# Kernel optimization log

Hardware: AMD Instinct MI355X
Metric: run time of the kernel (lower is better)

Reference implementation:

```python
"""One layer of a hybrid diffusion / flow-matching backbone over latent tokens.

Inputs:
  x      (BATCH, SEQ, D_MODEL)      noisy latent tokens (flattened grid, row = t // GRID_W, col = t % GRID_W)
  c      (BATCH, D_MODEL)           per-sample conditioning vector (timestep + pooled condition)
  ctx    (BATCH, CTX_LEN, D_MODEL)  context tokens (un-noised prefix, no grid / no position)
  c_ctx  (D_MODEL,)                 learned constant modulation vector for context tokens
  + per-layer weights stacked along a leading DEPTH axis.
Output:
  (BATCH, SEQ, D_MODEL) latent stream after DEPTH layers.

Each layer: sandwich-RMSNorm + adaLN mixing sub-layer in which differential attention and
bidirectional gated linear attention (GLA) run in parallel from one combined input projection,
each branch is projected to D_MODEL, merged by per-channel sigmoid gates, then one output
projection; followed by a sandwich-RMSNorm + adaLN squared-ReLU MLP.
"""
import math
import jax, jax.numpy as jnp
from jax import lax
import numpy as np

D_MODEL = 1024
BATCH = 8
SEQ = 8192
DEPTH = 1

GRID_W = 64
CTX_LEN = 256
DA_HEADS = 8
DA_DH = 64
DA_DV = 2 * DA_DH
Q_BLOCK = 128
GLA_HEADS = 4
GLA_DK = D_MODEL // (2 * GLA_HEADS)
GLA_DV = D_MODEL // GLA_HEADS
GLA_GATE_RANK = 16
GLA_GATE_NORM = 16.0
GLA_CHUNK = 64
D_FF = 4 * D_MODEL
ROPE_THETA = 10000.0
ROPE_AXIS_DIM = DA_DH // 2
N_BRANCH = 2
N_MOD = 6
EPS = 1e-6
IN_WIDTHS = (DA_HEADS * 2 * DA_DH,
             DA_HEADS * 2 * DA_DH,
             DA_HEADS * DA_DV,
             GLA_HEADS * GLA_DK,
             GLA_HEADS * GLA_DK,
             GLA_HEADS * GLA_DV,
             2 * GLA_GATE_RANK,
             GLA_HEADS * GLA_DV,
             N_BRANCH * D_MODEL)
D_IN = sum(IN_WIDTHS)


def rms_norm(x, gain):
    xf = x.astype(jnp.float32)
    y = xf * lax.rsqrt(jnp.mean(xf * xf, axis=-1, keepdims=True) + EPS)
    return (y * gain.astype(jnp.float32)).astype(x.dtype)


def modulate(x, shift, scale):
    return x * (1.0 + scale) + shift


def axial_angles(T):
    rows = T // GRID_W
    r, col = jnp.meshgrid(jnp.arange(rows), jnp.arange(GRID_W), indexing='ij')
    inv = ROPE_THETA ** (-jnp.arange(0, ROPE_AXIS_DIM, 2, dtype=jnp.float32) / ROPE_AXIS_DIM)
    ang_r = r.reshape(-1, 1).astype(jnp.float32) * inv
    ang_c = col.reshape(-1, 1).astype(jnp.float32) * inv
    return ang_r, ang_c


def rotate_half_pairs(x, ang):
    cos = jnp.cos(ang)[:, None, None, :].astype(x.dtype)
    sin = jnp.sin(ang)[:, None, None, :].astype(x.dtype)
    x1, x2 = jnp.split(x, 2, axis=-1)
    return jnp.concatenate([x1 * cos - x2 * sin, x2 * cos + x1 * sin], axis=-1)


def axial_rope(x, ang_r, ang_c):
    return jnp.concatenate([rotate_half_pairs(x[..., :ROPE_AXIS_DIM], ang_r),
                            rotate_half_pairs(x[..., ROPE_AXIS_DIM:], ang_c)], axis=-1)


def diff_attend(q, k, v, lam):
    B, Tq = q.shape[:2]
    nblk = Tq // Q_BLOCK
    qb = q.reshape(B, nblk, Q_BLOCK, DA_HEADS, 2, DA_DH).swapaxes(0, 1)
    scale = DA_DH ** -0.5

    def block(qi):
        s = jnp.einsum('bqhcd,bkhcd->bhcqk', qi, k).astype(jnp.float32) * scale
        p = jax.nn.softmax(s, axis=-1)
        p = p[:, :, 0] - lam * p[:, :, 1]
        return jnp.einsum('bhqk,bkhe->bqhe', p.astype(v.dtype), v)

    o = lax.map(block, qb)
    return o.swapaxes(0, 1).reshape(B, Tq, DA_HEADS, DA_DV)


def gla_chunk_scan(q, k, v, g, state):
    B, H, T, _ = q.shape
    dv = v.shape[-1]
    n = T // GLA_CHUNK

    def chunks(a):
        return jnp.moveaxis(a.astype(jnp.float32).reshape(B, H, n, GLA_CHUNK, a.shape[-1]), 2, 0)

    tri = jnp.tril(jnp.ones((GLA_CHUNK, GLA_CHUNK), dtype=bool))[:, :, None]

    def step(S, inp):
        qc, kc, vc, gc = inp
        b = jnp.cumsum(gc, axis=2)
        o_inter = jnp.einsum('bhik,bhkv->bhiv', qc * jnp.exp(b), S)
        diff = b[:, :, :, None, :] - b[:, :, None, :, :]
        decay = jnp.where(tri, jnp.exp(jnp.where(tri, diff, 0.0)), 0.0)
        A = jnp.einsum('bhik,bhjk,bhijk->bhij', qc, kc, decay)
        o_intra = jnp.einsum('bhij,bhjv->bhiv', A, vc)
        b_last = b[:, :, -1:]
        S = jnp.exp(b_last)[:, :, 0, :, None] * S + jnp.einsum(
            'bhjk,bhjv->bhkv', kc * jnp.exp(b_last - b), vc)
        return S, o_inter + o_intra

    S, o = lax.scan(step, state.astype(jnp.float32), (chunks(q), chunks(k), chunks(v), chunks(g)))
    return jnp.moveaxis(o, 0, 2).reshape(B, H, T, dv), S


def gla_final_state(k, v, g):
    b = jnp.cumsum(g.astype(jnp.float32), axis=2)
    w = jnp.exp(b[:, :, -1:] - b)
    return jnp.einsum('bhtk,bhtv->bhkv', k.astype(jnp.float32) * w, v.astype(jnp.float32))


def flip_t(a):
    return jnp.flip(a, axis=2)


def gla_bidir(q, k, v, g_f, g_b, S_f, S_b):
    o_f, _ = gla_chunk_scan(q, k, v, g_f, S_f)
    o_b, _ = gla_chunk_scan(flip_t(q), flip_t(k), flip_t(v), flip_t(g_b), S_b)
    return o_f + flip_t(o_b)


def project(h, w_in, w_gate_up, b_gate_up):
    B, T = h.shape[:2]
    parts = jnp.split(h @ w_in, np.cumsum(IN_WIDTHS)[:-1].tolist(), axis=-1)
    da_q, da_k, da_v, gq, gk, gv, g_low, g_out, merge = parts
    da_q = da_q.reshape(B, T, DA_HEADS, 2, DA_DH)
    da_k = da_k.reshape(B, T, DA_HEADS, 2, DA_DH)
    da_v = da_v.reshape(B, T, DA_HEADS, DA_DV)

    def heads(a, d):
        return a.reshape(B, T, GLA_HEADS, d).transpose(0, 2, 1, 3)

    gq = heads(gq, GLA_DK) * (GLA_DK ** -0.5)
    gk = heads(gk, GLA_DK)
    gv = heads(gv, GLA_DV)
    gate = jnp.einsum('btzr,zrk->btzk', g_low.reshape(B, T, 2, GLA_GATE_RANK), w_gate_up) + b_gate_up
    gate = jax.nn.log_sigmoid(gate.astype(jnp.float32)) / GLA_GATE_NORM
    g_f = heads(gate[:, :, 0], GLA_DK)
    g_b = heads(gate[:, :, 1], GLA_DK)
    return da_q, da_k, da_v, gq, gk, gv, g_f, g_b, g_out, merge


def finish_and_merge(o_da, o_gla, g_out, merge, p, lam_init):
    B, T = o_da.shape[:2]
    y_da = (rms_norm(o_da, p['da_head_norm']) * (1.0 - lam_init)).reshape(B, T, DA_HEADS * DA_DV)
    o_gla = jnp.swapaxes(o_gla, 1, 2).astype(g_out.dtype)
    y_gla = (rms_norm(o_gla, p['gla_head_norm'])
             * jax.nn.silu(g_out.reshape(B, T, GLA_HEADS, GLA_DV))).reshape(B, T, GLA_HEADS * GLA_DV)
    gates = jax.nn.sigmoid(merge).reshape(B, T, N_BRANCH, D_MODEL)
    y = gates[:, :, 0] * (y_da @ p['w_branch_da']) + gates[:, :, 1] * (y_gla @ p['w_branch_gla'])
    return y @ p['w_out']


def sq_relu_mlp(h, w_ff1, w_ff2):
    return jnp.square(jax.nn.relu(h @ w_ff1)) @ w_ff2


def trunk_layer(x, ctx, mod_lat, mod_ctx, p, layer_idx, update_ctx):
    T = x.shape[1]
    lam_init = 0.8 - 0.6 * math.exp(-0.3 * layer_idx)
    f32 = jnp.float32
    lam = (jnp.exp(jnp.sum(p['lambda_q1'].astype(f32) * p['lambda_k1'].astype(f32)))
           - jnp.exp(jnp.sum(p['lambda_q2'].astype(f32) * p['lambda_k2'].astype(f32))) + lam_init)
    sh1, sc1, gt1, sh2, sc2, gt2 = jnp.split(mod_lat, N_MOD, axis=-1)
    csh1, csc1, cgt1, csh2, csc2, cgt2 = jnp.split(mod_ctx, N_MOD, axis=-1)

    h = modulate(rms_norm(x, p['pre_norm1']), sh1, sc1)
    hc = modulate(rms_norm(ctx, p['pre_norm1']), csh1, csc1)
    da_q, da_k, da_v, gq, gk, gv, g_f, g_b, g_out, merge = project(h, p['w_in'], p['w_gate_up'], p['b_gate_up'])
    cda_q, cda_k, cda_v, cgq, cgk, cgv, cg_f, cg_b, cg_out, cmerge = project(hc, p['w_in'], p['w_gate_up'], p['b_gate_up'])

    ang_r, ang_c = axial_angles(T)
    q_lat = axial_rope(da_q, ang_r, ang_c)
    k_lat = axial_rope(da_k, ang_r, ang_c)
    k_all = jnp.concatenate([k_lat, cda_k], axis=1)
    v_all = jnp.concatenate([da_v, cda_v], axis=1)
    o_da = diff_attend(q_lat, k_all, v_all, lam)

    S_f = gla_final_state(cgk, cgv, cg_f)
    S_b = gla_final_state(flip_t(cgk), flip_t(cgv), flip_t(cg_b))
    o_gla = gla_bidir(gq, gk, gv, g_f, g_b, S_f, S_b)

    y = finish_and_merge(o_da, o_gla, g_out, merge, p, lam_init)
    x_new = x + gt1 * rms_norm(y, p['post_norm1'])

    h2 = modulate(rms_norm(x_new, p['pre_norm2']), sh2, sc2)
    x_new = x_new + gt2 * rms_norm(sq_relu_mlp(h2, p['w_ff1'], p['w_ff2']), p['post_norm2'])

    if update_ctx:
        o_da_c = diff_attend(cda_q, cda_k, cda_v, lam)
        zero_state = jnp.zeros_like(S_f)
        o_gla_c = gla_bidir(cgq, cgk, cgv, cg_f, cg_b, zero_state, zero_state)
        yc = finish_and_merge(o_da_c, o_gla_c, cg_out, cmerge, p, lam_init)
        ctx = ctx + cgt1 * rms_norm(yc, p['post_norm1'])
        hc2 = modulate(rms_norm(ctx, p['pre_norm2']), csh2, csc2)
        ctx = ctx + cgt2 * rms_norm(sq_relu_mlp(hc2, p['w_ff1'], p['w_ff2']), p['post_norm2'])
    return x_new, ctx


def setup_inputs(seed: int = 0) -> dict:
    key = jax.random.key(seed)
    ks = jax.random.split(key, 26)
    D = D_MODEL
    nrm = jax.random.normal
    f32 = jnp.float32

    def gain(k, d):
        return 1.0 + 0.05 * nrm(k, (DEPTH, d), f32)

    return {
        'x': nrm(ks[0], (BATCH, SEQ, D), f32),
        'c': nrm(ks[1], (BATCH, D), f32),
        'ctx': nrm(ks[2], (BATCH, CTX_LEN, D), f32),
        'c_ctx': nrm(ks[3], (D,), f32),
        'w_mod': nrm(ks[4], (DEPTH, D, N_MOD * D), f32) * (0.5 * D ** -0.5),
        'b_mod': 0.01 * nrm(ks[5], (DEPTH, N_MOD * D), f32),
        'pre_norm1': gain(ks[6], D),
        'w_in': nrm(ks[7], (DEPTH, D, D_IN), f32) * D ** -0.5,
        'w_gate_up': nrm(ks[8], (DEPTH, 2, GLA_GATE_RANK, GLA_HEADS * GLA_DK), f32) * GLA_GATE_RANK ** -0.5,
        'b_gate_up': 0.1 * nrm(ks[9], (DEPTH, 2, GLA_HEADS * GLA_DK), f32),
        'lambda_q1': 0.1 * nrm(ks[10], (DEPTH, DA_DH), f32),
        'lambda_k1': 0.1 * nrm(ks[11], (DEPTH, DA_DH), f32),
        'lambda_q2': 0.1 * nrm(ks[12], (DEPTH, DA_DH), f32),
        'lambda_k2': 0.1 * nrm(ks[13], (DEPTH, DA_DH), f32),
        'da_head_norm': gain(ks[14], DA_DV),
        'gla_head_norm': gain(ks[15], GLA_DV),
        'w_branch_da': nrm(ks[16], (DEPTH, DA_HEADS * DA_DV, D), f32) * (DA_HEADS * DA_DV) ** -0.5,
        'w_branch_gla': nrm(ks[17], (DEPTH, GLA_HEADS * GLA_DV, D), f32) * (GLA_HEADS * GLA_DV) ** -0.5,
        'w_out': nrm(ks[18], (DEPTH, D, D), f32) * D ** -0.5,
        'post_norm1': gain(ks[19], D),
        'pre_norm2': gain(ks[20], D),
        'w_ff1': nrm(ks[21], (DEPTH, D, D_FF), f32) * D ** -0.5,
        'w_ff2': nrm(ks[22], (DEPTH, D_FF, D), f32) * D_FF ** -0.5,
        'post_norm2': gain(ks[23], D),
    }


def reference(x, c, ctx, c_ctx, w_mod, b_mod, pre_norm1, w_in, w_gate_up, b_gate_up,
              lambda_q1, lambda_k1, lambda_q2, lambda_k2, da_head_norm, gla_head_norm,
              w_branch_da, w_branch_gla, w_out, post_norm1, pre_norm2, w_ff1, w_ff2, post_norm2):
    for layer in range(DEPTH):
        mod_lat = (jax.nn.silu(c) @ w_mod[layer] + b_mod[layer])[:, None, :]
        mod_ctx = (jax.nn.silu(c_ctx) @ w_mod[layer] + b_mod[layer])[None, None, :]
        p = {
            'pre_norm1': pre_norm1[layer], 'w_in': w_in[layer],
            'w_gate_up': w_gate_up[layer], 'b_gate_up': b_gate_up[layer],
            'lambda_q1': lambda_q1[layer], 'lambda_k1': lambda_k1[layer],
            'lambda_q2': lambda_q2[layer], 'lambda_k2': lambda_k2[layer],
            'da_head_norm': da_head_norm[layer], 'gla_head_norm': gla_head_norm[layer],
            'w_branch_da': w_branch_da[layer], 'w_branch_gla': w_branch_gla[layer],
            'w_out': w_out[layer], 'post_norm1': post_norm1[layer],
            'pre_norm2': pre_norm2[layer], 'w_ff1': w_ff1[layer], 'w_ff2': w_ff2[layer],
            'post_norm2': post_norm2[layer],
        }
        x, ctx = trunk_layer(x, ctx, mod_lat, mod_ctx, p, layer, layer + 1 < DEPTH)
    return x
```

## Files before the change

### kernel.hip

```cpp
#include <hip/hip_runtime.h>
#include <hip/hip_cooperative_groups.h>
#include <cstdio>
namespace cg = cooperative_groups;

typedef unsigned short bf16_t;
typedef short bf16x8 __attribute__((ext_vector_type(8)));
typedef float f32x16 __attribute__((ext_vector_type(16)));
typedef float f32x4 __attribute__((ext_vector_type(4)));
typedef float f32x2 __attribute__((ext_vector_type(2)));
typedef __bf16 bf2_t __attribute__((ext_vector_type(2)));
typedef _Float16 h4_t __attribute__((ext_vector_type(4)));

#define DI __device__ __forceinline__
#define MFMA32(a, b, c) __builtin_amdgcn_mfma_f32_32x32x16_bf16((a), (b), (c), 0, 0, 0)

constexpr int NT = 512;
constexpr int TLAT = 8192, NB = 8, NLAT = 65536, NROW = 67584, TKV = 8448;
constexpr float EPS = 1e-6f;
constexpr size_t MiB = 1048576;
constexpr size_t OFF_WIN = 0;
constexpr size_t OFF_WDA = OFF_WIN + 8448ull * 1024 * 2;
constexpr size_t OFF_WGLA = OFF_WDA + 2 * MiB;
constexpr size_t OFF_WOUT = OFF_WGLA + 2 * MiB;
constexpr size_t OFF_WFF1 = OFF_WOUT + 2 * MiB;
constexpr size_t OFF_WFF2 = OFF_WFF1 + 8 * MiB;
constexpr size_t OFF_MODP = OFF_WFF2 + 8 * MiB;
constexpr size_t OFF_ROPE = OFF_MODP + 16ull * 9 * 6144 * 4;
constexpr size_t OFF_GLOW = OFF_ROPE + 16384;
constexpr size_t OFF_KMAX = OFF_GLOW + 67584ull * 32 * 4;
constexpr size_t OFF_BAR = OFF_KMAX + 1024;
constexpr size_t R_H = 64 * MiB;
constexpr size_t R_Q = R_H + 132 * MiB;
constexpr size_t R_K = R_Q + 128 * MiB;
constexpr size_t R_VT = R_K + 132 * MiB;
constexpr size_t R_GQ = R_VT + 132 * MiB;
constexpr size_t R_GK = R_GQ + 64 * MiB;
constexpr size_t R_GVT = R_GK + 66 * MiB;
constexpr size_t R_SG = R_GVT + 132 * MiB;
constexpr size_t WS_END = R_SG + 128 * MiB;
static_assert(OFF_BAR + 1024 <= R_H, "small region overflow");
static_assert(WS_END <= 1024 * MiB, "workspace overflow");
constexpr size_t R_BF = R_Q;
constexpr size_t R_BB = R_Q + 66 * MiB;
constexpr size_t R_OF = R_K + 4 * MiB;
constexpr size_t R_OB = R_VT;
constexpr size_t R_YGLA = R_GQ;
constexpr size_t R_Y = R_GVT;
constexpr size_t R_Y2 = R_SG;
constexpr size_t R_H2 = R_H;
constexpr size_t R_U = R_Q;
constexpr size_t R_Y3 = R_GVT;

struct Params {
    const float *x, *c, *ctx, *c_ctx, *w_mod, *b_mod, *pre_norm1, *w_in, *w_gate_up, *b_gate_up;
    const float *lq1, *lk1, *lq2, *lk2, *da_hn, *gla_hn, *w_bda, *w_bgla, *w_out, *post_norm1, *pre_norm2, *w_ff1, *w_ff2, *post_norm2;
    float* out;
    char* ws;
};

DI unsigned pk2(float a, float b) { f32x2 v = {a, b}; bf2_t r = __builtin_convertvector(v, bf2_t); return __builtin_bit_cast(unsigned, r); }
DI bf16_t bf1(float a) { __bf16 r = (__bf16)a; return __builtin_bit_cast(unsigned short, r); }
DI float bflo(unsigned v) { return __uint_as_float(v << 16); }
DI float bfhi(unsigned v) { return __uint_as_float(v & 0xffff0000u); }
DI float wave_sum(float v) {
#pragma unroll
    for (int o = 32; o >= 1; o >>= 1) v += __shfl_xor(v, o);
    return v;
}
DI int get_tid() { int t = threadIdx.x; asm volatile("" : "+v"(t)); return t; }
DI float sigmoidf_(float x) { return 1.0f / (1.0f + __expf(-x)); }

template <int MODE>
DI void repack(const float* __restrict__ src, int K, int Nsrc, bf16_t* __restrict__ dst, int Nd, long gtid, long gsz) {
    const long total = (long)Nd * (K / 8);
    for (long it = gtid; it < total; it += gsz) {
        const int n = (int)(it % Nd), kc = (int)(it / Nd);
        int col = n; bool valid = true;
        if (MODE == 1) { if (n < 5120) col = n; else if (n < 8192) col = n + 32; else if (n < 8224) col = n - 8192 + 5120; else valid = false; }
        float v[8];
#pragma unroll
        for (int j = 0; j < 8; ++j) v[j] = valid ? src[(size_t)(kc * 8 + j) * Nsrc + col] : 0.f;
        uint4 o; o.x = pk2(v[0], v[1]); o.y = pk2(v[2], v[3]); o.z = pk2(v[4], v[5]); o.w = pk2(v[6], v[7]);
        *(uint4*)(dst + (size_t)n * K + kc * 8) = o;
    }
}

DI void sincos_acc(float a, float& s, float& c) {
    const float q = rintf(a * 0.63661977236758134f);
    float r = fmaf(-q, 1.5703125f, a); r = fmaf(-q, 4.837512969970703125e-4f, r); r = fmaf(-q, 7.54978995489188216e-8f, r);
    const float r2 = r * r;
    const float sp = r + r * r2 * (-1.6666666666e-1f + r2 * (8.3333333333e-3f + r2 * (-1.98412698e-4f + r2 * 2.7557319e-6f)));
    const float cp = 1.0f + r2 * (-0.5f + r2 * (4.16666666667e-2f + r2 * (-1.38888888889e-3f + r2 * (2.48015873e-5f + r2 * -2.75573192e-7f))));
    const int qi = ((int)q) & 3;
    s = (qi == 0) ? sp : (qi == 1) ? cp : (qi == 2) ? -sp : -cp;
    c = (qi == 0) ? cp : (qi == 1) ? -sp : (qi == 2) ? -cp : sp;
}

DI void phase_prep(const Params& p, char* smem) {
    const int tid = get_tid();
    const long gsz = (long)gridDim.x * NT, gtid = (long)blockIdx.x * NT + tid;
    char* ws = p.ws;
    repack<1>(p.w_in, 1024, 8224, (bf16_t*)(ws + OFF_WIN), 8448, gtid, gsz);
    repack<0>(p.w_bda, 1024, 1024, (bf16_t*)(ws + OFF_WDA), 1024, gtid, gsz);
    repack<0>(p.w_bgla, 1024, 1024, (bf16_t*)(ws + OFF_WGLA), 1024, gtid, gsz);
    repack<0>(p.w_out, 1024, 1024, (bf16_t*)(ws + OFF_WOUT), 1024, gtid, gsz);
    repack<0>(p.w_ff1, 1024, 4096, (bf16_t*)(ws + OFF_WFF1), 4096, gtid, gsz);
    repack<0>(p.w_ff2, 4096, 1024, (bf16_t*)(ws + OFF_WFF2), 1024, gtid, gsz);
    if (gtid < 256) ((float*)(ws + OFF_KMAX))[gtid] = 0.f;
    if (gtid < 2048) {
        const int pos = (int)gtid >> 4, f = (int)gtid & 15;
        const float inv = exp2f(-(float)f * (13.287712379549449f / 16.0f));
        float s, c; sincos_acc((float)pos * inv, s, c);
        float* rt = (float*)(ws + OFF_ROPE);
        rt[gtid] = c; rt[2048 + gtid] = s;
    }
    float* sil = (float*)smem;
    float* modp = (float*)(ws + OFF_MODP);
    for (int item = blockIdx.x; item < 192; item += gridDim.x) {
        const int cb = item % 12, ks = item / 12;
        __syncthreads();
        for (int i = tid; i < 9 * 64; i += NT) {
            const int r = i >> 6, kk = i & 63;
            const float v = (r < 8) ? p.c[r * 1024 + ks * 64 + kk] : p.c_ctx[ks * 64 + kk];
            sil[i] = v * sigmoidf_(v);
        }
        __syncthreads();
        const int n = cb * 512 + tid;
        float acc[9];
#pragma unroll
        for (int r = 0; r < 9; ++r) acc[r] = 0.f;
        for (int kk = 0; kk < 64; ++kk) {
            const float w = p.w_mod[(size_t)(ks * 64 + kk) * 6144 + n];
#pragma unroll
            for (int r = 0; r < 9; ++r) acc[r] = fmaf(sil[r * 64 + kk], w, acc[r]);
        }
#pragma unroll
        for (int r = 0; r < 9; ++r) modp[(size_t)(ks * 9 + r) * 6144 + n] = acc[r];
    }
}

DI void load_mod(const Params& p, int r, int which, float* dst) {
    const float* modp = (const float*)(p.ws + OFF_MODP);
    for (int n = threadIdx.x; n < 1024; n += NT) {
        float a = p.b_mod[which * 1024 + n];
#pragma unroll
        for (int ks = 0; ks < 16; ++ks) a += modp[(size_t)(ks * 9 + r) * 6144 + which * 1024 + n];
        dst[n] = a;
    }
}

DI void phase_h(const Params& p, char* smem) {
    float* md = (float*)smem;
    const int tid = get_tid(), lane = tid & 63, w = tid >> 6;
    bf16_t* H = (bf16_t*)(p.ws + R_H);
    for (int tile = blockIdx.x; tile < 264; tile += gridDim.x) {
        const int r = tile < 256 ? (tile >> 5) : 8;
        __syncthreads();
        load_mod(p, r, 0, md); load_mod(p, r, 1, md + 1024);
        __syncthreads();
        for (int i = 0; i < 32; ++i) {
            const int row = tile * 256 + w * 32 + i;
            const float* src = row < NLAT ? p.x + (size_t)row * 1024 : p.ctx + (size_t)(row - NLAT) * 1024;
            f32x4 v[4]; float ss = 0.f;
#pragma unroll
            for (int j = 0; j < 4; ++j) { v[j] = *(const f32x4*)(src + lane * 4 + 256 * j); ss += v[j].x * v[j].x + v[j].y * v[j].y + v[j].z * v[j].z + v[j].w * v[j].w; }
            ss = wave_sum(ss);
            const float rs = rsqrtf(ss * (1.0f / 1024.0f) + EPS);
#pragma unroll
            for (int j = 0; j < 4; ++j) {
                const int col = lane * 4 + 256 * j;
                const f32x4 g = *(const f32x4*)(p.pre_norm1 + col);
                const f32x4 sh = *(const f32x4*)(md + col), sc = *(const f32x4*)(md + 1024 + col);
                const float o0 = v[j].x * rs * g.x * (1.f + sc.x) + sh.x, o1 = v[j].y * rs * g.y * (1.f + sc.y) + sh.y;
                const float o2 = v[j].z * rs * g.z * (1.f + sc.z) + sh.z, o3 = v[j].w * rs * g.w * (1.f + sc.w) + sh.w;
                uint2 o; o.x = pk2(o0, o1); o.y = pk2(o2, o3);
                *(uint2*)(H + (size_t)row * 1024 + col) = o;
            }
        }
    }
}

typedef __attribute__((address_space(3))) unsigned lds_u32;
DI lds_u32* to_lds(const void* p) { return (lds_u32*)(unsigned)(size_t)p; }
#define GLDS16(src, dst) __builtin_amdgcn_global_load_lds((const unsigned*)(src), to_lds(dst), 16, 0, 0)

template <bool SWAP, class Epi>
DI void gemm_tile(const bf16_t* A, int lda, const bf16_t* B, int ldb, int K, int m0, int n0, bool first, bool has_next, int nm0, int nn0, char* smem, Epi& epi) {
    const int tid = get_tid(), lane = tid & 63, w = tid >> 6, wm = w >> 2, wn = w & 3, l31 = lane & 31, hh = lane >> 5;
    f32x16 acc[4][2];
#pragma unroll
    for (int i = 0; i < 4; ++i)
#pragma unroll
        for (int j = 0; j < 2; ++j)
#pragma unroll
            for (int e = 0; e < 16; ++e) acc[i][j][e] = 0.f;
    const int srow = 8 * w + (lane >> 3), schunk = (lane & 7) ^ (4 * (w & 1) + (lane >> 4));
    const bf16_t* ga = A + (size_t)(m0 + srow) * lda + schunk * 8;
    const bf16_t* gb = B + (size_t)(n0 + srow) * ldb + schunk * 8;
    const bf16_t* nga = A + (size_t)(nm0 + srow) * lda + schunk * 8;
    const bf16_t* ngb = B + (size_t)(nn0 + srow) * ldb + schunk * 8;
    const int sw = (l31 >> 1) & 7;
    const int aofs = (128 * wm + l31) * 128, bofs = 32768 + (64 * wn + l31) * 128;
    char* sdst = smem + w * 1024;
#define GEMM_STAGE(pa, pb, buf, kt_) do { _Pragma("unroll") for (int i = 0; i < 4; ++i) { \
        GLDS16(pa + (size_t)i * 64 * lda + (kt_) * 64, sdst + (buf) * 65536 + i * 8192); \
        GLDS16(pb + (size_t)i * 64 * ldb + (kt_) * 64, sdst + (buf) * 65536 + 32768 + i * 8192); } } while (0)
    if (first) {
        GEMM_STAGE(ga, gb, 0, 0);
        asm volatile("s_waitcnt vmcnt(0)" ::: "memory");
        __syncthreads();
    }
    const int KT = K >> 6;
    for (int kt = 0; kt < KT; ++kt) {
        const int cur = kt & 1;
        if (kt + 1 < KT) GEMM_STAGE(ga, gb, cur ^ 1, kt + 1);
        else if (has_next) GEMM_STAGE(nga, ngb, cur ^ 1, 0);
        const char* sb = smem + cur * 65536;
#pragma unroll
        for (int ks = 0; ks < 4; ++ks) {
            const int co = ((2 * ks + hh) ^ sw) << 4;
            bf16x8 af[4], bf[2];
#pragma unroll
            for (int mi = 0; mi < 4; ++mi) af[mi] = *(const bf16x8*)(sb + aofs + mi * 4096 + co);
#pragma unroll
            for (int ni = 0; ni < 2; ++ni) bf[ni] = *(const bf16x8*)(sb + bofs + ni * 4096 + co);
#pragma unroll
            for (int mi = 0; mi < 4; ++mi)
#pragma unroll
                for (int ni = 0; ni < 2; ++ni) acc[mi][ni] = SWAP ? MFMA32(af[mi], bf[ni], acc[mi][ni]) : MFMA32(bf[ni], af[mi], acc[mi][ni]);
        }
        asm volatile("s_waitcnt vmcnt(0)" ::: "memory");
        __syncthreads();
    }
#undef GEMM_STAGE
#pragma unroll
    for (int mi = 0; mi < 4; ++mi)
#pragma unroll
        for (int ni = 0; ni < 2; ++ni) {
            if constexpr (SWAP) epi.vt(m0 + 128 * wm + 32 * mi + 4 * hh, n0 + 64 * wn + 32 * ni + l31, acc[mi][ni]);
            else epi(m0 + 128 * wm + 32 * mi + l31, n0 + 64 * wn + 32 * ni, acc[mi][ni], hh);
            asm volatile("" ::: "memory");
        }
}

DI void tile_map(int id, int MT, int NTl, int& mt, int& nt) {
    const int x = id & 7, local = id >> 3, mtx = MT >> 3;
    const int full = mtx >> 2, per = 4 * NTl;
    int patch = local / per, wv = local - patch * per, pm = 4;
    if (patch >= full) { patch = full; wv = local - full * per; pm = mtx - full * 4; }
    const int mo = wv % pm; nt = wv / pm;
    mt = (patch * 4 + mo) * 8 + x;
}

template <bool VSWAP, class Epi>
DI void gemm_phase_ex(const bf16_t* A, int lda, const bf16_t* B, int ldb, int K, int MT, int NTl, char* smem, Epi& epi, int bid, int nblk) {
    const int total = MT * NTl;
    bool first = true;
    for (int id = bid; id < total; id += nblk) {
        int mt, nt, mt2 = 0, nt2 = 0; tile_map(id, MT, NTl, mt, nt);
        const bool has_next = id + nblk < total;
        if (has_next) tile_map(id + nblk, MT, NTl, mt2, nt2);
        if constexpr (VSWAP) { if (Epi::is_vt(nt)) { gemm_tile<true>(A, lda, B, ldb, K, mt * 256, nt * 256, first, has_next, mt2 * 256, nt2 * 256, smem, epi); first = false; continue; } }
        gemm_tile<false>(A, lda, B, ldb, K, mt * 256, nt * 256, first, has_next, mt2 * 256, nt2 * 256, smem, epi);
        first = false;
    }
}
template <class Epi>
DI void gemm_phase(const bf16_t* A, int lda, const bf16_t* B, int ldb, int K, int MT, int NTl, char* smem, Epi& epi) {
    gemm_phase_ex<false>(A, lda, B, ldb, K, MT, NTl, smem, epi, blockIdx.x, gridDim.x);
}

DI float xhalf_max(float v) {
    typedef unsigned u32x2 __attribute__((ext_vector_type(2)));
    const unsigned u = __float_as_uint(v);
    const u32x2 r = __builtin_amdgcn_permlane32_swap(u, u, false, false);
    return fmaxf(__uint_as_float(r[0]), __uint_as_float(r[1]));
}
DI float xhalf_sum(float v) {
    typedef unsigned u32x2 __attribute__((ext_vector_type(2)));
    const unsigned u = __float_as_uint(v);
    const u32x2 r = __builtin_amdgcn_permlane32_swap(u, u, false, false);
    return __uint_as_float(r[0]) + __uint_as_float(r[1]);
}
struct EpiIn {
    bf16_t *Q, *Kk, *Vt, *gq, *gk, *gvT, *sg, *mg; float* glow; const float* rope; float* kmax;
    static DI bool is_vt(int nt) { return (nt >= 8 && nt < 12) || (nt >= 16 && nt < 20); }
    DI void vt(int row0, int col, const f32x16& v) const {
        int b, t;
        if (row0 < NLAT) { b = row0 >> 13; t = row0 & 8191; } else { const int r2 = row0 - NLAT; b = r2 >> 8; t = TLAT + (r2 & 255); }
        bf16_t* dst;
        if (col < 3072) { const int c = col - 2048; dst = Vt + (size_t)((b * 8 + (c >> 7)) * 128 + (c & 127)) * TKV + t; }
        else { const int c = col - 4096; dst = gvT + (size_t)((b * 4 + (c >> 8)) * 256 + (c & 255)) * TKV + t; }
#pragma unroll
        for (int g = 0; g < 4; ++g) { uint2 u; u.x = pk2(v[4 * g], v[4 * g + 1]); u.y = pk2(v[4 * g + 2], v[4 * g + 3]); *(uint2*)(dst + 8 * g) = u; }
    }
    DI void operator()(int row, int cb, const f32x16& v, int hh) const {
        if (cb >= 8224) return;
        const bool lat = row < NLAT;
        int b, t;
        if (lat) { b = row >> 13; t = row & 8191; } else { const int r2 = row - NLAT; b = r2 >> 8; t = TLAT + (r2 & 255); }
        if (cb < 2048) {
            const bool isq = cb < 1024;
            if (isq && !lat) return;
            const int c = cb & 1023, head = c >> 7, comp = (c >> 6) & 1, half = (c >> 5) & 1;
            float o[16];
            if (lat) {
                const int pos = half ? (t & 63) : (t >> 6);
                const float* cs = rope + pos * 16; const float* sn = rope + 2048 + pos * 16;
#pragma unroll
                for (int g = 0; g < 2; ++g) {
                    const f32x4 c4 = *(const f32x4*)(cs + 8 * g + 4 * hh), s4 = *(const f32x4*)(sn + 8 * g + 4 * hh);
#pragma unroll
                    for (int j = 0; j < 4; ++j) {
                        const float x1 = v[4 * g + j], x2 = v[4 * (g + 2) + j];
                        o[4 * g + j] = x1 * c4[j] - x2 * s4[j];
                        o[4 * (g + 2) + j] = x2 * c4[j] + x1 * s4[j];
                    }
                }
            } else {
#pragma unroll
                for (int e = 0; e < 16; ++e) o[e] = v[e];
            }
            if (!isq) {
                float ssq = 0.f;
#pragma unroll
                for (int e = 0; e < 16; ++e) ssq += o[e] * o[e];
                ssq = xhalf_sum(ssq);
#pragma unroll
                for (int of = 16; of >= 1; of >>= 1) ssq = fmaxf(ssq, __shfl_xor(ssq, of));
                if ((threadIdx.x & 63) == 0) atomicMax((unsigned*)(kmax + ((b * 8 + head) * 2 + comp) * 2 + half), __float_as_uint(ssq));
            }
            const float scl = isq ? 0.125f * 1.4426950408889634f : 1.0f;
            bf16_t* dst = isq ? Q + ((size_t)((b * 8 + head) * 2 + comp) * TLAT + t) * 64 : Kk + ((size_t)((b * 8 + head) * 2 + comp) * TKV + t) * 64;
#pragma unroll
            for (int g = 0; g < 4; ++g) {
                uint2 u; u.x = pk2(o[4 * g] * scl, o[4 * g + 1] * scl); u.y = pk2(o[4 * g + 2] * scl, o[4 * g + 3] * scl);
                *(uint2*)(dst + 32 * half + 8 * g + 4 * hh) = u;
            }
        } else if (cb < 3072) {
            const int c = cb - 2048, head = c >> 7, dv0 = c & 127;
            bf16_t* dst = Vt + (size_t)((b * 8 + head) * 128 + dv0) * TKV + t;
#pragma unroll
            for (int e = 0; e < 16; ++e) dst[(size_t)(8 * (e >> 2) + 4 * hh + (e & 3)) * TKV] = bf1(v[e]);
        } else if (cb < 4096) {
            const bool isq = cb < 3584;
            if (isq && !lat) return;
            const int c = (cb - 3072) & 511;
            const float scl = isq ? 0.08838834764831845f : 1.0f;
            bf16_t* dst = (isq ? gq : gk) + (size_t)row * 512 + c;
#pragma unroll
            for (int g = 0; g < 4; ++g) {
                uint2 u; u.x = pk2(v[4 * g] * scl, v[4 * g + 1] * scl); u.y = pk2(v[4 * g + 2] * scl, v[4 * g + 3] * scl);
                *(uint2*)(dst + 8 * g + 4 * hh) = u;
            }
        } else if (cb < 5120) {
            const int c = cb - 4096, head = c >> 8, dv0 = c & 255;
            bf16_t* dst = gvT + (size_t)((b * 4 + head) * 256 + dv0) * TKV + t;
#pragma unroll
            for (int e = 0; e < 16; ++e) dst[(size_t)(8 * (e >> 2) + 4 * hh + (e & 3)) * TKV] = bf1(v[e]);
        } else if (cb < 6144) {
            if (!lat) return;
            bf16_t* dst = sg + (size_t)row * 1024 + (cb - 5120);
#pragma unroll
            for (int g = 0; g < 4; ++g) {
                float s[4];
#pragma unroll
                for (int j = 0; j < 4; ++j) { const float xx = v[4 * g + j]; s[j] = xx * sigmoidf_(xx); }
                uint2 u; u.x = pk2(s[0], s[1]); u.y = pk2(s[2], s[3]);
                *(uint2*)(dst + 8 * g + 4 * hh) = u;
            }
        } else if (cb < 8192) {
            if (!lat) return;
            bf16_t* dst = mg + (size_t)row * 2048 + (cb - 6144);
#pragma unroll
            for (int g = 0; g < 4; ++g) {
                uint2 u; u.x = pk2(sigmoidf_(v[4 * g]), sigmoidf_(v[4 * g + 1])); u.y = pk2(sigmoidf_(v[4 * g + 2]), sigmoidf_(v[4 * g + 3]));
                *(uint2*)(dst + 8 * g + 4 * hh) = u;
            }
        } else {
            float* dst = glow + (size_t)row * 32;
#pragma unroll
            for (int g = 0; g < 4; ++g) { f32x4 u = {v[4 * g], v[4 * g + 1], v[4 * g + 2], v[4 * g + 3]}; *(f32x4*)(dst + 8 * g + 4 * hh) = u; }
        }
    }
};

struct EpiGate0 {
    bf16_t* mg;
    DI void operator()(int row, int cb, const f32x16& v, int hh) const {
#pragma unroll
        for (int g = 0; g < 4; ++g) {
            const int col = cb + 8 * g + 4 * hh;
            const uint2 m = *(const uint2*)(mg + (size_t)row * 2048 + col);
            uint2 u; u.x = pk2(v[4 * g] * bflo(m.x), v[4 * g + 1] * bfhi(m.x)); u.y = pk2(v[4 * g + 2] * bflo(m.y), v[4 * g + 3] * bfhi(m.y));
            *(uint2*)(mg + (size_t)row * 2048 + col) = u;
        }
    }
};
struct EpiGate1 {
    bf16_t* Y; const bf16_t* mg;
    DI void operator()(int row, int cb, const f32x16& v, int hh) const {
#pragma unroll
        for (int g = 0; g < 4; ++g) {
            const int col = cb + 8 * g + 4 * hh;
            const uint2 m = *(const uint2*)(mg + (size_t)row * 2048 + 1024 + col);
            const uint2 pr = *(const uint2*)(mg + (size_t)row * 2048 + col);
            uint2 u; u.x = pk2(bflo(pr.x) + v[4 * g] * bflo(m.x), bfhi(pr.x) + v[4 * g + 1] * bfhi(m.x));
            u.y = pk2(bflo(pr.y) + v[4 * g + 2] * bflo(m.y), bfhi(pr.y) + v[4 * g + 3] * bfhi(m.y));
            *(uint2*)(Y + (size_t)row * 1024 + col) = u;
        }
    }
};
template <int ACT>
struct EpiStore {
    bf16_t* O; int ldo;
    DI void operator()(int row, int cb, const f32x16& v, int hh) const {
#pragma unroll
        for (int g = 0; g < 4; ++g) {
            float s[4];
#pragma unroll
            for (int j = 0; j < 4; ++j) { float xx = v[4 * g + j]; if (ACT == 1) { xx = fmaxf(xx, 0.f); xx = xx * xx; } s[j] = xx; }
            uint2 u; u.x = pk2(s[0], s[1]); u.y = pk2(s[2], s[3]);
            *(uint2*)(O + (size_t)row * ldo + cb + 8 * g + 4 * hh) = u;
        }
    }
};

DI int kappa(int r) { return (r & ~12) | ((r & 4) << 1) | ((r & 8) >> 1); }

DI float max16(const f32x16& s) {
    const float a = fmaxf(fmaxf(fmaxf(s[0], s[1]), fmaxf(s[2], s[3])), fmaxf(fmaxf(s[4], s[5]), fmaxf(s[6], s[7])));
    const float b = fmaxf(fmaxf(fmaxf(s[8], s[9]), fmaxf(s[10], s[11])), fmaxf(fmaxf(s[12], s[13]), fmaxf(s[14], s[15])));
    return fmaxf(a, b);
}

template <bool FAST>
DI void attn_kloop(char* smem, char* sdst, const bf16_t* gk0, const bf16_t* gk1, const bf16_t* gv, int comp, int krow, int ksw, int vsw, int l31, int hh,
                   const bf16x8 (&qf)[4], f32x16 (&O)[4], float& m, float& l) {
#define ATT_STAGE(buf, kt_) do { _Pragma("unroll") for (int jj = 0; jj < 2; ++jj) { \
            GLDS16(gk0 + (size_t)((kt_) * 128 + 64 * jj) * 64, sdst + (buf) * 65536 + jj * 8192); \
            GLDS16(gk1 + (size_t)((kt_) * 128 + 64 * jj) * 64, sdst + (buf) * 65536 + 16384 + jj * 8192); } \
            _Pragma("unroll") for (int jj = 0; jj < 4; ++jj) GLDS16(gv + (size_t)(32 * jj) * TKV + (kt_) * 128, sdst + (buf) * 65536 + 32768 + jj * 8192); } while (0)
    ATT_STAGE(0, 0);
    asm volatile("s_waitcnt vmcnt(0)" ::: "memory");
    __syncthreads();
    f32x16 sinit;
#pragma unroll
    for (int e = 0; e < 16; ++e) sinit[e] = FAST ? -m : 0.f;
    constexpr int NKT = TKV / 128;
    for (int kt = 0; kt < NKT; ++kt) {
        const int cur = kt & 1;
        if (kt + 1 < NKT) ATT_STAGE(cur ^ 1, kt + 1);
        const char* sb = smem + cur * 65536;
        const char* skc = sb + comp * 16384;
        if (FAST) {
            bf16x8 kf[4];
#pragma unroll
            for (int ks = 0; ks < 4; ++ks) kf[ks] = *(const bf16x8*)(skc + krow * 128 + (((2 * ks + hh) ^ ksw) << 4));
            f32x16 Sn = MFMA32(kf[0], qf[0], sinit);
            Sn = MFMA32(kf[1], qf[1], Sn); Sn = MFMA32(kf[2], qf[2], Sn); Sn = MFMA32(kf[3], qf[3], Sn);
#pragma unroll
            for (int sub = 0; sub < 4; ++sub) {
                const f32x16 Sc = Sn;
                bf16x8 va[4], vb[4];
#pragma unroll
                for (int dt = 0; dt < 4; ++dt) {
                    const char* vr = sb + 32768 + (32 * dt + l31) * 256;
                    va[dt] = *(const bf16x8*)(vr + (((4 * sub + hh) ^ vsw) << 4));
                    vb[dt] = *(const bf16x8*)(vr + (((4 * sub + 2 + hh) ^ vsw) << 4));
                }
                if (sub < 3) {
#pragma unroll
                    for (int ks = 0; ks < 4; ++ks) kf[ks] = *(const bf16x8*)(skc + (32 * (sub + 1) + krow) * 128 + (((2 * ks + hh) ^ ksw) << 4));
                }
                __builtin_amdgcn_sched_barrier(0);
                float pv[16];
#pragma unroll
                for (int e = 0; e < 16; ++e) { pv[e] = __builtin_amdgcn_exp2f(Sc[e]); l += pv[e]; }
                typedef unsigned u32x4 __attribute__((ext_vector_type(4)));
                const u32x4 ua = {pk2(pv[0], pv[1]), pk2(pv[2], pv[3]), pk2(pv[4], pv[5]), pk2(pv[6], pv[7])};
                const u32x4 ub = {pk2(pv[8], pv[9]), pk2(pv[10], pv[11]), pk2(pv[12], pv[13]), pk2(pv[14], pv[15])};
                const bf16x8 pb0 = __builtin_bit_cast(bf16x8, ua), pb1 = __builtin_bit_cast(bf16x8, ub);
                if (sub < 3) {
                    O[0] = MFMA32(va[0], pb0, O[0]); Sn = MFMA32(kf[0], qf[0], sinit);
                    O[1] = MFMA32(va[1], pb0, O[1]); Sn = MFMA32(kf[1], qf[1], Sn);
                    O[2] = MFMA32(va[2], pb0, O[2]); Sn = MFMA32(kf[2], qf[2], Sn);
                    O[3] = MFMA32(va[3], pb0, O[3]); Sn = MFMA32(kf[3], qf[3], Sn);
                } else {
                    O[0] = MFMA32(va[0], pb0, O[0]); O[1] = MFMA32(va[1], pb0, O[1]); O[2] = MFMA32(va[2], pb0, O[2]); O[3] = MFMA32(va[3], pb0, O[3]);
                }
                O[0] = MFMA32(vb[0], pb1, O[0]); O[1] = MFMA32(vb[1], pb1, O[1]); O[2] = MFMA32(vb[2], pb1, O[2]); O[3] = MFMA32(vb[3], pb1, O[3]);
            }
        } else {
        f32x16 S[4];
#pragma unroll
        for (int sub = 0; sub < 4; ++sub) {
#pragma unroll
            for (int ks = 0; ks < 4; ++ks) {
                const bf16x8 kf = *(const bf16x8*)(skc + (32 * sub + krow) * 128 + (((2 * ks + hh) ^ ksw) << 4));
                S[sub] = MFMA32(kf, qf[ks], ks == 0 ? sinit : S[sub]);
            }
        }
        {
            float mt = fmaxf(fmaxf(max16(S[0]), max16(S[1])), fmaxf(max16(S[2]), max16(S[3])));
            mt = xhalf_max(mt);
            if (__any(mt > m + 8.0f)) {
                const float mn = fmaxf(m, mt);
                const float al = __builtin_amdgcn_exp2f(m - mn);
                l *= al;
#pragma unroll
                for (int d = 0; d < 4; ++d)
#pragma unroll
                    for (int e = 0; e < 16; ++e) O[d][e] *= al;
                m = mn;
            }
        }
#pragma unroll
        for (int sub = 0; sub < 4; ++sub) {
            float pv[16];
#pragma unroll
            for (int e = 0; e < 16; ++e) { pv[e] = __builtin_amdgcn_exp2f(S[sub][e] - m); l += pv[e]; }
            typedef unsigned u32x4 __attribute__((ext_vector_type(4)));
            const u32x4 ua = {pk2(pv[0], pv[1]), pk2(pv[2], pv[3]), pk2(pv[4], pv[5]), pk2(pv[6], pv[7])};
            const u32x4 ub = {pk2(pv[8], pv[9]), pk2(pv[10], pv[11]), pk2(pv[12], pv[13]), pk2(pv[14], pv[15])};
            const bf16x8 pb0 = __builtin_bit_cast(bf16x8, ua), pb1 = __builtin_bit_cast(bf16x8, ub);
#pragma unroll
            for (int dt = 0; dt < 4; ++dt) {
                const char* vr = sb + 32768 + (32 * dt + l31) * 256;
                const bf16x8 v0 = *(const bf16x8*)(vr + (((4 * sub + hh) ^ vsw) << 4));
                const bf16x8 v1 = *(const bf16x8*)(vr + (((4 * sub + 2 + hh) ^ vsw) << 4));
                O[dt] = MFMA32(v0, pb0, O[dt]);
                O[dt] = MFMA32(v1, pb1, O[dt]);
            }
        }
        }
        asm volatile("s_waitcnt vmcnt(0)" ::: "memory");
        __syncthreads();
    }
#undef ATT_STAGE
}

DI void phase_attn(const Params& p, char* smem) {
    const int tid = get_tid(), lane = tid & 63, w = tid >> 6, l31 = lane & 31, hh = lane >> 5;
    const int g = w >> 1, comp = w & 1;
    const bf16_t* Q = (const bf16_t*)(p.ws + R_Q);
    const bf16_t* Kk = (const bf16_t*)(p.ws + R_K);
    const bf16_t* Vt = (const bf16_t*)(p.ws + R_VT);
    const float* kmax = (const float*)(p.ws + OFF_KMAX);
    bf16_t* YDA = (bf16_t*)(p.ws + R_H);
    float d1 = 0.f, d2 = 0.f;
    for (int i = 0; i < 64; ++i) { d1 += p.lq1[i] * p.lk1[i]; d2 += p.lq2[i] * p.lk2[i]; }
    const float lam = __expf(d1) - __expf(d2) + 0.2f;
    const int krs = 8 * w + (lane >> 3), kcs = (lane & 7) ^ (4 * (w & 1) + (lane >> 4));
    const int vrs = 4 * w + (lane >> 4), vcs = (lane & 15) ^ ((4 * w + (lane >> 4)) & 15);
    const int krow = kappa(l31);
    const int ksw = (krow >> 1) & 7, vsw = l31 & 15;
    float* xbuf = (float*)smem + g * 4096;
    char* sdst = smem + w * 1024;
    for (int id = blockIdx.x; id < 4096; id += gridDim.x) {
        const int x = id & 7, j = id >> 3, bh = (j >> 6) * 8 + x, qt = j & 63;
        const int b = bh >> 3, h = bh & 7;
        const bf16_t* qp = Q + ((size_t)(bh * 2 + comp) * TLAT + qt * 128 + g * 32 + l31) * 64 + hh * 8;
        bf16x8 qf[4];
#pragma unroll
        for (int ks = 0; ks < 4; ++ks) qf[ks] = *(const bf16x8*)(qp + ks * 16);
        float qn = 0.f;
#pragma unroll
        for (int ks = 0; ks < 4; ++ks)
#pragma unroll
            for (int e = 0; e < 8; ++e) { const float qv = __uint_as_float(((unsigned)(unsigned short)qf[ks][e]) << 16); qn += qv * qv; }
        qn = xhalf_sum(qn);
        const float kb = sqrtf(kmax[(bh * 2 + comp) * 2] + kmax[(bh * 2 + comp) * 2 + 1]);
        const float mb = sqrtf(qn) * kb * 1.01f + 1e-3f;
        const bf16_t* gk0 = Kk + ((size_t)(bh * 2 + 0) * TKV + krs) * 64 + kcs * 8;
        const bf16_t* gk1 = gk0 + (size_t)TKV * 64;
        const bf16_t* gv = Vt + ((size_t)bh * 128 + vrs) * TKV + vcs * 8;
        f32x16 O[4];
#pragma unroll
        for (int d = 0; d < 4; ++d)
#pragma unroll
            for (int e = 0; e < 16; ++e) O[d][e] = 0.f;
        float m, l = 0.f;
        const int slow = __syncthreads_or(!(mb <= 60.0f));
        if (!slow) { m = mb; attn_kloop<true>(smem, sdst, gk0, gk1, gv, comp, krow, ksw, vsw, l31, hh, qf, O, m, l); }
        else { m = -INFINITY; attn_kloop<false>(smem, sdst, gk0, gk1, gv, comp, krow, ksw, vsw, l31, hh, qf, O, m, l); }
        l = xhalf_sum(l);
        if (comp == 1) {
            const float i1 = lam / l;
#pragma unroll
            for (int d = 0; d < 4; ++d)
#pragma unroll
                for (int e = 0; e < 16; ++e) xbuf[(d * 16 + e) * 64 + lane] = O[d][e] * i1;
        }
        __syncthreads();
        if (comp == 0) {
            const float i0 = 1.0f / l;
            float ss = 0.f;
#pragma unroll
            for (int d = 0; d < 4; ++d)
#pragma unroll
                for (int e = 0; e < 16; ++e) { const float o = O[d][e] * i0 - xbuf[(d * 16 + e) * 64 + lane]; O[d][e] = o; ss += o * o; }
            ss = xhalf_sum(ss);
            const float rs = rsqrtf(ss * (1.0f / 128.0f) + EPS) * 0.8f;
            const int t = qt * 128 + g * 32 + l31;
            bf16_t* dst = YDA + ((size_t)b * TLAT + t) * 1024 + h * 128;
#pragma unroll
            for (int d = 0; d < 4; ++d)
#pragma unroll
                for (int gg = 0; gg < 4; ++gg) {
                    const int dv = 32 * d + 8 * gg + 4 * hh;
                    const f32x4 hn = *(const f32x4*)(p.da_hn + dv);
                    uint2 u; u.x = pk2(O[d][4 * gg] * rs * hn.x, O[d][4 * gg + 1] * rs * hn.y); u.y = pk2(O[d][4 * gg + 2] * rs * hn.z, O[d][4 * gg + 3] * rs * hn.w);
                    *(uint2*)(dst + dv) = u;
                }
        }
    }
}

DI void phase_gate(const Params& p, char* smem) {
    const int tid = get_tid();
    const float* glow = (const float*)(p.ws + OFF_GLOW);
    float* sg = (float*)smem;
    float wf[16], wb[16];
#pragma unroll
    for (int r = 0; r < 16; ++r) { wf[r] = p.w_gate_up[(size_t)r * 512 + tid]; wb[r] = p.w_gate_up[(size_t)(16 + r) * 512 + tid]; }
    const float biasf = p.b_gate_up[tid], biasb = p.b_gate_up[512 + tid];
    _Float16* BF = (_Float16*)(p.ws + R_BF);
    _Float16* BB = (_Float16*)(p.ws + R_BB);
    for (int ch = blockIdx.x; ch < 1056; ch += gridDim.x) {
        __syncthreads();
        *(f32x4*)(sg + tid * 4) = *(const f32x4*)(glow + (size_t)ch * 2048 + tid * 4);
        __syncthreads();
        float run = 0.f;
#pragma unroll 4
        for (int i = 0; i < 64; ++i) {
            const float* gl = sg + i * 32;
            float a = biasf;
#pragma unroll
            for (int r = 0; r < 16; ++r) a = fmaf(gl[r], wf[r], a);
            const float ls = fminf(a, 0.f) - __logf(1.0f + __expf(-fabsf(a)));
            run += ls * (1.0f / 16.0f);
            BF[(size_t)(ch * 64 + i) * 512 + tid] = (_Float16)run;
        }
        run = 0.f;
#pragma unroll 4
        for (int i = 63; i >= 0; --i) {
            const float* gl = sg + i * 32 + 16;
            float a = biasb;
#pragma unroll
            for (int r = 0; r < 16; ++r) a = fmaf(gl[r], wb[r], a);
            const float ls = fminf(a, 0.f) - __logf(1.0f + __expf(-fabsf(a)));
            run += ls * (1.0f / 16.0f);
            BB[(size_t)(ch * 64 + i) * 512 + tid] = (_Float16)run;
        }
    }
}

struct GlaRegs { uint2 k[2][2], q[2][2], bb[2][2], bl[2][2]; uint4 v[4]; };

DI void phase_gla(const Params& p, char* smem) {
    const int tid = get_tid(), lane = tid & 63, w = tid >> 6, l31 = lane & 31, hh = lane >> 5;
    const int unit = blockIdx.x, dir = unit & 1, bh = unit >> 1, b = bh >> 2, h = bh & 3;
    const bf16_t* gq = (const bf16_t*)(p.ws + R_GQ);
    const bf16_t* gk = (const bf16_t*)(p.ws + R_GK);
    const bf16_t* gvT = (const bf16_t*)(p.ws + R_GVT) + (size_t)bh * 256 * TKV;
    const _Float16* B16 = (const _Float16*)(p.ws + (dir ? R_BB : R_BF));
    bf16_t* Oo = (bf16_t*)(p.ws + (dir ? R_OB : R_OF));
    char* sQt = smem;
    char* sKt = smem + 16384;
    char* sKh = smem + 32768;
    char* sVT = smem + 49152;
    char* sA = smem + 81920;
    float* sD = (float*)(smem + 90112);
    f32x16 S[4];
#pragma unroll
    for (int k = 0; k < 4; ++k)
#pragma unroll
        for (int e = 0; e < 16; ++e) S[k][e] = 0.f;
    const int sw = (l31 >> 1) & 7;
    GlaRegs R;
    auto chunk_info = [&](int step, int& rowbase, int& tcol, bool& emit) {
        if (step < 4) { const int cc = dir ? 3 - step : step; rowbase = NLAT + b * 256 + cc * 64; tcol = TLAT + cc * 64; emit = false; }
        else { const int cc = dir ? 127 - (step - 4) : step - 4; rowbase = b * TLAT + cc * 64; tcol = cc * 64; emit = true; }
    };
    auto load_chunk = [&](int step) {
        int rowbase, tcol; bool emit; chunk_info(step, rowbase, tcol, emit);
        const int rl = rowbase + (dir ? 0 : 63);
#pragma unroll
        for (int i = 0; i < 2; ++i) {
            const int item = tid + NT * i, tok = item >> 4, c = item & 15, d0 = 16 * (c >> 1) + 4 * (c & 1);
            const size_t ro = (size_t)(rowbase + tok) * 512 + h * 128 + d0;
            R.k[i][0] = *(const uint2*)(gk + ro); R.k[i][1] = *(const uint2*)(gk + ro + 8);
            if (emit) { R.q[i][0] = *(const uint2*)(gq + ro); R.q[i][1] = *(const uint2*)(gq + ro + 8); }
            else { R.q[i][0] = make_uint2(0, 0); R.q[i][1] = make_uint2(0, 0); }
            R.bb[i][0] = *(const uint2*)(B16 + ro); R.bb[i][1] = *(const uint2*)(B16 + ro + 8);
            const size_t rlo = (size_t)rl * 512 + h * 128 + d0;
            R.bl[i][0] = *(const uint2*)(B16 + rlo); R.bl[i][1] = *(const uint2*)(B16 + rlo + 8);
        }
#pragma unroll
        for (int i = 0; i < 4; ++i) R.v[i] = *(const uint4*)(gvT + (size_t)((tid >> 3) + 64 * i) * TKV + tcol + (tid & 7) * 8);
    };
    auto stage_chunk = [&]() {
#pragma unroll
        for (int i = 0; i < 2; ++i) {
            const int item = tid + NT * i, tok = item >> 4, c = item & 15, d0 = 16 * (c >> 1) + 4 * (c & 1);
            float qo[8], ko[8];
#pragma unroll
            for (int g = 0; g < 2; ++g) {
                const h4_t bv = __builtin_bit_cast(h4_t, R.bb[i][g]), lv = __builtin_bit_cast(h4_t, R.bl[i][g]);
                const float kk[4] = {bflo(R.k[i][g].x), bfhi(R.k[i][g].x), bflo(R.k[i][g].y), bfhi(R.k[i][g].y)};
                const float qq[4] = {bflo(R.q[i][g].x), bfhi(R.q[i][g].x), bflo(R.q[i][g].y), bfhi(R.q[i][g].y)};
#pragma unroll
                for (int j = 0; j < 4; ++j) {
                    const float bb = (float)bv[j], bl = (float)lv[j];
                    qo[4 * g + j] = qq[j] * __expf(bb);
                    ko[4 * g + j] = kk[j] * __expf(-bb);
                    const float kh = kk[j] * __expf(bl - bb);
                    const int dk = d0 + 8 * g + j;
                    *(bf16_t*)(sKh + dk * 128 + ((((tok >> 3) ^ ((dk >> 1) & 7))) << 4) + (tok & 7) * 2) = bf1(kh);
                    if (tok == 0) sD[dk] = __expf(bl);
                }
            }
            const int po = tok * 256 + ((c ^ (tok & 15)) << 4);
            uint4 uq, uk;
            uq.x = pk2(qo[0], qo[1]); uq.y = pk2(qo[2], qo[3]); uq.z = pk2(qo[4], qo[5]); uq.w = pk2(qo[6], qo[7]);
            uk.x = pk2(ko[0], ko[1]); uk.y = pk2(ko[2], ko[3]); uk.z = pk2(ko[4], ko[5]); uk.w = pk2(ko[6], ko[7]);
            *(uint4*)(sQt + po) = uq; *(uint4*)(sKt + po) = uk;
        }
#pragma unroll
        for (int i = 0; i < 4; ++i) {
            const int row = (tid >> 3) + 64 * i, scn = tid & 7;
            *(uint4*)(sVT + row * 128 + ((scn ^ ((row >> 1) & 7)) << 4)) = R.v[i];
        }
    };
    load_chunk(0);
    for (int step = 0; step < 132; ++step) {
        int rowbase, tcol; bool emit; chunk_info(step, rowbase, tcol, emit);
        stage_chunk();
        __syncthreads();
        if (step + 1 < 132) load_chunk(step + 1);
        const int dvb = 32 * w;
        if (emit) {
            if (w < 4) {
                const int ti = w >> 1, tj = w & 1;
                f32x16 a;
#pragma unroll
                for (int e = 0; e < 16; ++e) a[e] = 0.f;
                const bool dead = dir ? (tj < ti) : (tj > ti);
                if (!dead) {
#pragma unroll
                    for (int ks = 0; ks < 8; ++ks) {
                        const int ri = 32 * ti + l31, rj = 32 * tj + l31, c = 2 * ks + hh;
                        const bf16x8 af = *(const bf16x8*)(sQt + ri * 256 + ((c ^ (ri & 15)) << 4));
                        const bf16x8 bf = *(const bf16x8*)(sKt + rj * 256 + ((c ^ (rj & 15)) << 4));
                        a = MFMA32(af, bf, a);
                    }
                }
                const int jj = 32 * tj + l31;
#pragma unroll
                for (int e = 0; e < 16; ++e) {
                    const int ii = 32 * ti + (e & 3) + 8 * (e >> 2) + 4 * hh;
                    const bool keep = dir ? (jj >= ii) : (jj <= ii);
                    *(bf16_t*)(sA + ii * 128 + ((((jj >> 3) ^ ((ii >> 1) & 7))) << 4) + (jj & 7) * 2) = bf1(keep ? a[e] : 0.f);
                }
            }
            f32x16 o[2];
#pragma unroll
            for (int mt = 0; mt < 2; ++mt)
#pragma unroll
                for (int e = 0; e < 16; ++e) o[mt][e] = 0.f;
#pragma unroll
            for (int kt = 0; kt < 4; ++kt)
#pragma unroll
                for (int s = 0; s < 2; ++s) {
                    typedef unsigned u32x4 __attribute__((ext_vector_type(4)));
                    u32x4 pu = {pk2(S[kt][8 * s], S[kt][8 * s + 1]), pk2(S[kt][8 * s + 2], S[kt][8 * s + 3]), pk2(S[kt][8 * s + 4], S[kt][8 * s + 5]), pk2(S[kt][8 * s + 6], S[kt][8 * s + 7])};
                    const bf16x8 sf = __builtin_bit_cast(bf16x8, pu);
#pragma unroll
                    for (int mt = 0; mt < 2; ++mt) {
                        const int ri = 32 * mt + l31, c = 4 * kt + 2 * s + hh;
                        const bf16x8 af = *(const bf16x8*)(sQt + ri * 256 + ((c ^ (ri & 15)) << 4));
                        o[mt] = MFMA32(af, sf, o[mt]);
                    }
                }
            __syncthreads();
#pragma unroll
            for (int s2 = 0; s2 < 4; ++s2) {
                const int c = 2 * s2 + hh;
                const bf16x8 vf = *(const bf16x8*)(sVT + (dvb + l31) * 128 + ((c ^ sw) << 4));
#pragma unroll
                for (int mt = 0; mt < 2; ++mt) {
                    const bf16x8 af = *(const bf16x8*)(sA + (32 * mt + l31) * 128 + ((c ^ sw) << 4));
                    o[mt] = MFMA32(af, vf, o[mt]);
                }
            }
            bf16_t* od = Oo + (size_t)rowbase * 1024 + h * 256 + dvb + l31;
#pragma unroll
            for (int mt = 0; mt < 2; ++mt)
#pragma unroll
                for (int e = 0; e < 16; ++e) od[(size_t)(32 * mt + (e & 3) + 8 * (e >> 2) + 4 * hh) * 1024] = bf1(o[mt][e]);
        }
#pragma unroll
        for (int kt = 0; kt < 4; ++kt)
#pragma unroll
            for (int g4 = 0; g4 < 4; ++g4) {
                const f32x4 dd = *(const f32x4*)(sD + 32 * kt + 8 * g4 + 4 * hh);
#pragma unroll
                for (int jq = 0; jq < 4; ++jq) S[kt][4 * g4 + jq] *= dd[jq];
            }
#pragma unroll
        for (int s2 = 0; s2 < 4; ++s2) {
            const int c = 2 * s2 + hh;
            const bf16x8 vf = *(const bf16x8*)(sVT + (dvb + l31) * 128 + ((c ^ sw) << 4));
#pragma unroll
            for (int kt = 0; kt < 4; ++kt) {
                const bf16x8 af = *(const bf16x8*)(sKh + (32 * kt + l31) * 128 + ((c ^ sw) << 4));
                S[kt] = MFMA32(af, vf, S[kt]);
            }
        }
        __syncthreads();
    }
}

DI void phase_combine(const Params& p) {
    const int tid = get_tid(), lane = tid & 63, w = tid >> 6;
    const bf16_t* OF = (const bf16_t*)(p.ws + R_OF);
    const bf16_t* OB = (const bf16_t*)(p.ws + R_OB);
    const bf16_t* SG = (const bf16_t*)(p.ws + R_SG);
    bf16_t* Y = (bf16_t*)(p.ws + R_YGLA);
    for (int row = blockIdx.x * 8 + w; row < NLAT; row += gridDim.x * 8) {
        const size_t o = (size_t)row * 1024 + lane * 16;
        const uint4 a0 = *(const uint4*)(OF + o), a1 = *(const uint4*)(OF + o + 8);
        const uint4 b0 = *(const uint4*)(OB + o), b1 = *(const uint4*)(OB + o + 8);
        const uint4 g0 = *(const uint4*)(SG + o), g1 = *(const uint4*)(SG + o + 8);
        const unsigned au[8] = {a0.x, a0.y, a0.z, a0.w, a1.x, a1.y, a1.z, a1.w};
        const unsigned bu[8] = {b0.x, b0.y, b0.z, b0.w, b1.x, b1.y, b1.z, b1.w};
        const unsigned gu[8] = {g0.x, g0.y, g0.z, g0.w, g1.x, g1.y, g1.z, g1.w};
        float v[16]; float ss = 0.f;
#pragma unroll
        for (int e = 0; e < 8; ++e) { v[2 * e] = bflo(au[e]) + bflo(bu[e]); v[2 * e + 1] = bfhi(au[e]) + bfhi(bu[e]); ss += v[2 * e] * v[2 * e] + v[2 * e + 1] * v[2 * e + 1]; }
#pragma unroll
        for (int of = 8; of >= 1; of >>= 1) ss += __shfl_xor(ss, of);
        const float rs = rsqrtf(ss * (1.0f / 256.0f) + EPS);
        const float* gn = p.gla_hn + ((lane * 16) & 255);
        unsigned ou[8];
#pragma unroll
        for (int e = 0; e < 8; ++e) ou[e] = pk2(v[2 * e] * rs * gn[2 * e] * bflo(gu[e]), v[2 * e + 1] * rs * gn[2 * e + 1] * bfhi(gu[e]));
        *(uint4*)(Y + o) = make_uint4(ou[0], ou[1], ou[2], ou[3]);
        *(uint4*)(Y + o + 8) = make_uint4(ou[4], ou[5], ou[6], ou[7]);
    }
}

template <int MODE>
DI void phase_rows(const Params& p, char* smem) {
    float* md = (float*)smem;
    const int tid = get_tid(), lane = tid & 63, w = tid >> 6;
    const bf16_t* Yin = (const bf16_t*)(p.ws + (MODE == 0 ? R_Y2 : R_Y3));
    bf16_t* H2 = (bf16_t*)(p.ws + R_H2);
    const float* pn = MODE == 0 ? p.post_norm1 : p.post_norm2;
    for (int tile = blockIdx.x; tile < 256; tile += gridDim.x) {
        const int r = tile >> 5;
        __syncthreads();
        if (MODE == 0) { load_mod(p, r, 2, md); load_mod(p, r, 3, md + 1024); load_mod(p, r, 4, md + 2048); }
        else load_mod(p, r, 5, md);
        __syncthreads();
        for (int i = 0; i < 32; ++i) {
            const int row = tile * 256 + w * 32 + i;
            float y[16]; float ss = 0.f;
#pragma unroll
            for (int j = 0; j < 4; ++j) {
                const uint2 u = *(const uint2*)(Yin + (size_t)row * 1024 + lane * 4 + 256 * j);
                y[4 * j] = bflo(u.x); y[4 * j + 1] = bfhi(u.x); y[4 * j + 2] = bflo(u.y); y[4 * j + 3] = bfhi(u.y);
                ss += y[4 * j] * y[4 * j] + y[4 * j + 1] * y[4 * j + 1] + y[4 * j + 2] * y[4 * j + 2] + y[4 * j + 3] * y[4 * j + 3];
            }
            ss = wave_sum(ss);
            const float rs = rsqrtf(ss * (1.0f / 1024.0f) + EPS);
            float xn[16]; float s2 = 0.f;
#pragma unroll
            for (int j = 0; j < 4; ++j) {
                const int col = lane * 4 + 256 * j;
                const float* xs = (MODE == 0 ? p.x : (const float*)p.out) + (size_t)row * 1024 + col;
                const f32x4 xv = *(const f32x4*)xs, g = *(const f32x4*)(pn + col), gt = *(const f32x4*)(md + col);
#pragma unroll
                for (int e = 0; e < 4; ++e) { xn[4 * j + e] = xv[e] + gt[e] * (y[4 * j + e] * rs * g[e]); s2 += xn[4 * j + e] * xn[4 * j + e]; }
                f32x4 ov = {xn[4 * j], xn[4 * j + 1], xn[4 * j + 2], xn[4 * j + 3]};
                *(f32x4*)(p.out + (size_t)row * 1024 + col) = ov;
            }
            if (MODE == 0) {
                s2 = wave_sum(s2);
                const float rs2 = rsqrtf(s2 * (1.0f / 1024.0f) + EPS);
#pragma unroll
                for (int j = 0; j < 4; ++j) {
                    const int col = lane * 4 + 256 * j;
                    const f32x4 g = *(const f32x4*)(p.pre_norm2 + col), sh = *(const f32x4*)(md + 1024 + col), sc = *(const f32x4*)(md + 2048 + col);
                    float o[4];
#pragma unroll
                    for (int e = 0; e < 4; ++e) o[e] = xn[4 * j + e] * rs2 * g[e] * (1.f + sc[e]) + sh[e];
                    uint2 u; u.x = pk2(o[0], o[1]); u.y = pk2(o[2], o[3]);
                    *(uint2*)(H2 + (size_t)row * 1024 + col) = u;
                }
            }
        }
    }
}

DI void gsync(unsigned* bar, unsigned& epoch) {
    __syncthreads();
    epoch += gridDim.x;
    if (threadIdx.x == 0) {
        __threadfence();
        atomicAdd(bar, 1u);
        while (__hip_atomic_load(bar, __ATOMIC_RELAXED, __HIP_MEMORY_SCOPE_AGENT) < epoch) __builtin_amdgcn_s_sleep(1);
        __threadfence();
    }
    __syncthreads();
}

__global__ void __launch_bounds__(NT) fwd_megakernel(Params p) {
    __shared__ __attribute__((aligned(16))) char smem[131072];
    cg::grid_group grid = cg::this_grid();
    char* ws = p.ws;
    unsigned* bar = (unsigned*)(ws + OFF_BAR);
    unsigned epoch = 0;
    phase_prep(p, smem);
    grid.sync();
    phase_h(p, smem);
    gsync(bar, epoch);
    {
        EpiIn e; e.Q = (bf16_t*)(ws + R_Q); e.Kk = (bf16_t*)(ws + R_K); e.Vt = (bf16_t*)(ws + R_VT); e.gq = (bf16_t*)(ws + R_GQ); e.gk = (bf16_t*)(ws + R_GK);
        e.gvT = (bf16_t*)(ws + R_GVT); e.sg = (bf16_t*)(ws + R_SG); e.mg = (bf16_t*)p.out; e.glow = (float*)(ws + OFF_GLOW); e.rope = (const float*)(ws + OFF_ROPE); e.kmax = (float*)(ws + OFF_KMAX);
        gemm_phase_ex<true>((const bf16_t*)(ws + R_H), 1024, (const bf16_t*)(ws + OFF_WIN), 1024, 1024, 264, 33, smem, e, blockIdx.x, gridDim.x);
    }
    gsync(bar, epoch);
    phase_attn(p, smem);
    gsync(bar, epoch);
    phase_gate(p, smem);
    gsync(bar, epoch);
    if (blockIdx.x < 64) phase_gla(p, smem);
    else {
        EpiGate0 e0; e0.mg = (bf16_t*)p.out;
        gemm_phase_ex<false>((const bf16_t*)(ws + R_H), 1024, (const bf16_t*)(ws + OFF_WDA), 1024, 1024, 256, 4, smem, e0, blockIdx.x - 64, gridDim.x - 64);
    }
    gsync(bar, epoch);
    phase_combine(p);
    gsync(bar, epoch);
    {
        EpiGate1 e1; e1.Y = (bf16_t*)(ws + R_Y); e1.mg = (const bf16_t*)p.out;
        gemm_phase((const bf16_t*)(ws + R_YGLA), 1024, (const bf16_t*)(ws + OFF_WGLA), 1024, 1024, 256, 4, smem, e1);
    }
    gsync(bar, epoch);
    {
        EpiStore<0> e; e.O = (bf16_t*)(ws + R_Y2); e.ldo = 1024;
        gemm_phase((const bf16_t*)(ws + R_Y), 1024, (const bf16_t*)(ws + OFF_WOUT), 1024, 1024, 256, 4, smem, e);
    }
    gsync(bar, epoch);
    phase_rows<0>(p, smem);
    gsync(bar, epoch);
    {
        EpiStore<1> e; e.O = (bf16_t*)(ws + R_U); e.ldo = 4096;
        gemm_phase((const bf16_t*)(ws + R_H2), 1024, (const bf16_t*)(ws + OFF_WFF1), 1024, 1024, 256, 16, smem, e);
    }
    gsync(bar, epoch);
    {
        EpiStore<0> e; e.O = (bf16_t*)(ws + R_Y3); e.ldo = 1024;
        gemm_phase((const bf16_t*)(ws + R_U), 4096, (const bf16_t*)(ws + OFF_WFF2), 4096, 4096, 256, 4, smem, e);
    }
    gsync(bar, epoch);
    phase_rows<1>(p, smem);
}

extern "C" void kernel_launch(void* const* d_in, const int* in_sizes, int n_in, void* d_out, int out_size, void* d_ws, size_t ws_size, hipStream_t stream) {
    static int grid_blocks = 0;
    if (!grid_blocks) {
        int dev = 0, cus = 0, per_cu = 0;
        hipGetDevice(&dev);
        hipDeviceGetAttribute(&cus, hipDeviceAttributeMultiprocessorCount, dev);
        hipOccupancyMaxActiveBlocksPerMultiprocessor(&per_cu, fwd_megakernel, NT, 0);
        if (per_cu < 1) per_cu = 1;
        grid_blocks = cus * per_cu;
        if (grid_blocks > 256) grid_blocks = 256;
    }
    Params p{};
    const float* const* in = (const float* const*)d_in;
    p.x = in[0]; p.c = in[1]; p.ctx = in[2]; p.c_ctx = in[3]; p.w_mod = in[4]; p.b_mod = in[5]; p.pre_norm1 = in[6]; p.w_in = in[7];
    p.w_gate_up = in[8]; p.b_gate_up = in[9]; p.lq1 = in[10]; p.lk1 = in[11]; p.lq2 = in[12]; p.lk2 = in[13]; p.da_hn = in[14]; p.gla_hn = in[15];
    p.w_bda = in[16]; p.w_bgla = in[17]; p.w_out = in[18]; p.post_norm1 = in[19]; p.pre_norm2 = in[20]; p.w_ff1 = in[21]; p.w_ff2 = in[22]; p.post_norm2 = in[23];
    p.out = (float*)d_out; p.ws = (char*)d_ws;
    hipMemsetAsync((char*)d_ws + OFF_BAR, 0, 256, stream);
    void* args[] = {&p};
    hipError_t e = hipLaunchCooperativeKernel((void*)fwd_megakernel, dim3(grid_blocks), dim3(NT), args, 0, stream);
    if (e != hipSuccess) fprintf(stderr, "cooperative launch failed: %s (grid %d)\n", hipGetErrorString(e), grid_blocks);
}
```

Baseline: 8.662 ms.

## Fuse post-attention GEMM chain per row panel and switch GEMM to 16x16 MFMA

Several unrelated changes land together. The post-combine stages (GLA branch projection, output projection, rows norm, FF1, FF2, final rows) now run per 256-row panel inside one block, which removes five grid-wide barriers and keeps intermediates local. The GEMM tile switches from 32x32x16 to 16x16x32 MFMA with a new epilogue layout, and V-transposed stores are handled only through the swapped-tile path. Repacking of the later weights moves into the idle blocks of the GLA phase, and phase_h now processes two rows per wave. Smaller edits reorder V-fragment loads in attention with a sched barrier, add a custom tile map for the context rows, and move the combine output buffer. The per-panel schedule risks load imbalance, since 256 panels of uneven work are spread over the grid.

```diff
diff --git a/kernel.hip b/kernel.hip
--- a/kernel.hip
+++ b/kernel.hip
@@ -44,7 +44,7 @@
 constexpr size_t R_BB = R_Q + 66 * MiB;
 constexpr size_t R_OF = R_K + 4 * MiB;
 constexpr size_t R_OB = R_VT;
-constexpr size_t R_YGLA = R_GQ;
+constexpr size_t R_YGLA = R_SG;
 constexpr size_t R_Y = R_GVT;
 constexpr size_t R_Y2 = R_SG;
 constexpr size_t R_H2 = R_H;
@@ -102,10 +102,6 @@
     char* ws = p.ws;
     repack<1>(p.w_in, 1024, 8224, (bf16_t*)(ws + OFF_WIN), 8448, gtid, gsz);
     repack<0>(p.w_bda, 1024, 1024, (bf16_t*)(ws + OFF_WDA), 1024, gtid, gsz);
-    repack<0>(p.w_bgla, 1024, 1024, (bf16_t*)(ws + OFF_WGLA), 1024, gtid, gsz);
-    repack<0>(p.w_out, 1024, 1024, (bf16_t*)(ws + OFF_WOUT), 1024, gtid, gsz);
-    repack<0>(p.w_ff1, 1024, 4096, (bf16_t*)(ws + OFF_WFF1), 4096, gtid, gsz);
-    repack<0>(p.w_ff2, 4096, 1024, (bf16_t*)(ws + OFF_WFF2), 1024, gtid, gsz);
     if (gtid < 256) ((float*)(ws + OFF_KMAX))[gtid] = 0.f;
     if (gtid < 2048) {
         const int pos = (int)gtid >> 4, f = (int)gtid & 15;
@@ -149,58 +145,70 @@
     }
 }
 
+DI void h_row2(const Params& p, const float* md, bf16_t* H, int rowA, int rowB, int lane) {
+    const float* sa = rowA < NLAT ? p.x + (size_t)rowA * 1024 : p.ctx + (size_t)(rowA - NLAT) * 1024;
+    const float* sbp = rowB < NLAT ? p.x + (size_t)rowB * 1024 : p.ctx + (size_t)(rowB - NLAT) * 1024;
+    f32x4 va[4], vb[4]; float sa2 = 0.f, sb2 = 0.f;
+#pragma unroll
+    for (int j = 0; j < 4; ++j) { va[j] = *(const f32x4*)(sa + lane * 4 + 256 * j); vb[j] = *(const f32x4*)(sbp + lane * 4 + 256 * j); }
+#pragma unroll
+    for (int j = 0; j < 4; ++j) {
+        sa2 += va[j].x * va[j].x + va[j].y * va[j].y + va[j].z * va[j].z + va[j].w * va[j].w;
+        sb2 += vb[j].x * vb[j].x + vb[j].y * vb[j].y + vb[j].z * vb[j].z + vb[j].w * vb[j].w;
+    }
+    sa2 = wave_sum(sa2); sb2 = wave_sum(sb2);
+    const float ra = rsqrtf(sa2 * (1.0f / 1024.0f) + EPS), rb = rsqrtf(sb2 * (1.0f / 1024.0f) + EPS);
+#pragma unroll
+    for (int j = 0; j < 4; ++j) {
+        const int col = lane * 4 + 256 * j;
+        const f32x4 g = *(const f32x4*)(p.pre_norm1 + col);
+        const f32x4 sh = *(const f32x4*)(md + col), sc = *(const f32x4*)(md + 1024 + col);
+        float oa[4], ob[4];
+#pragma unroll
+        for (int e = 0; e < 4; ++e) { const float gm = g[e] * (1.f + sc[e]); oa[e] = va[j][e] * ra * gm + sh[e]; ob[e] = vb[j][e] * rb * gm + sh[e]; }
+        uint2 o; o.x = pk2(oa[0], oa[1]); o.y = pk2(oa[2], oa[3]);
+        *(uint2*)(H + (size_t)rowA * 1024 + col) = o;
+        o.x = pk2(ob[0], ob[1]); o.y = pk2(ob[2], ob[3]);
+        *(uint2*)(H + (size_t)rowB * 1024 + col) = o;
+    }
+}
+
 DI void phase_h(const Params& p, char* smem) {
     float* md = (float*)smem;
     const int tid = get_tid(), lane = tid & 63, w = tid >> 6;
     bf16_t* H = (bf16_t*)(p.ws + R_H);
-    for (int tile = blockIdx.x; tile < 264; tile += gridDim.x) {
-        const int r = tile < 256 ? (tile >> 5) : 8;
-        __syncthreads();
-        load_mod(p, r, 0, md); load_mod(p, r, 1, md + 1024);
-        __syncthreads();
-        for (int i = 0; i < 32; ++i) {
-            const int row = tile * 256 + w * 32 + i;
-            const float* src = row < NLAT ? p.x + (size_t)row * 1024 : p.ctx + (size_t)(row - NLAT) * 1024;
-            f32x4 v[4]; float ss = 0.f;
-#pragma unroll
-            for (int j = 0; j < 4; ++j) { v[j] = *(const f32x4*)(src + lane * 4 + 256 * j); ss += v[j].x * v[j].x + v[j].y * v[j].y + v[j].z * v[j].z + v[j].w * v[j].w; }
-            ss = wave_sum(ss);
-            const float rs = rsqrtf(ss * (1.0f / 1024.0f) + EPS);
-#pragma unroll
-            for (int j = 0; j < 4; ++j) {
-                const int col = lane * 4 + 256 * j;
-                const f32x4 g = *(const f32x4*)(p.pre_norm1 + col);
-                const f32x4 sh = *(const f32x4*)(md + col), sc = *(const f32x4*)(md + 1024 + col);
-                const float o0 = v[j].x * rs * g.x * (1.f + sc.x) + sh.x, o1 = v[j].y * rs * g.y * (1.f + sc.y) + sh.y;
-                const float o2 = v[j].z * rs * g.z * (1.f + sc.z) + sh.z, o3 = v[j].w * rs * g.w * (1.f + sc.w) + sh.w;
-                uint2 o; o.x = pk2(o0, o1); o.y = pk2(o2, o3);
-                *(uint2*)(H + (size_t)row * 1024 + col) = o;
-            }
-        }
-    }
+    for (int tile = blockIdx.x; tile < 256; tile += gridDim.x) {
+        __syncthreads();
+        load_mod(p, tile >> 5, 0, md); load_mod(p, tile >> 5, 1, md + 1024);
+        __syncthreads();
+        for (int i = 0; i < 16; ++i) h_row2(p, md, H, tile * 256 + w * 32 + i, tile * 256 + w * 32 + 16 + i, lane);
+    }
+    __syncthreads();
+    load_mod(p, 8, 0, md); load_mod(p, 8, 1, md + 1024);
+    __syncthreads();
+    for (int r2 = blockIdx.x * 8 + w; r2 < 1024; r2 += gridDim.x * 8) h_row2(p, md, H, NLAT + 2 * r2, NLAT + 2 * r2 + 1, lane);
 }
 
 typedef __attribute__((address_space(3))) unsigned lds_u32;
 DI lds_u32* to_lds(const void* p) { return (lds_u32*)(unsigned)(size_t)p; }
 #define GLDS16(src, dst) __builtin_amdgcn_global_load_lds((const unsigned*)(src), to_lds(dst), 16, 0, 0)
 
+#define MFMA16(a, b, c) __builtin_amdgcn_mfma_f32_16x16x32_bf16((a), (b), (c), 0, 0, 0)
 template <bool SWAP, class Epi>
 DI void gemm_tile(const bf16_t* A, int lda, const bf16_t* B, int ldb, int K, int m0, int n0, bool first, bool has_next, int nm0, int nn0, char* smem, Epi& epi) {
-    const int tid = get_tid(), lane = tid & 63, w = tid >> 6, wm = w >> 2, wn = w & 3, l31 = lane & 31, hh = lane >> 5;
-    f32x16 acc[4][2];
-#pragma unroll
-    for (int i = 0; i < 4; ++i)
-#pragma unroll
-        for (int j = 0; j < 2; ++j)
-#pragma unroll
-            for (int e = 0; e < 16; ++e) acc[i][j][e] = 0.f;
+    const int tid = get_tid(), lane = tid & 63, w = tid >> 6, wm = w >> 2, wn = w & 3, l15 = lane & 15, q = lane >> 4;
+    f32x4 acc[8][4];
+#pragma unroll
+    for (int i = 0; i < 8; ++i)
+#pragma unroll
+        for (int j = 0; j < 4; ++j) acc[i][j] = (f32x4){0.f, 0.f, 0.f, 0.f};
     const int srow = 8 * w + (lane >> 3), schunk = (lane & 7) ^ (4 * (w & 1) + (lane >> 4));
     const bf16_t* ga = A + (size_t)(m0 + srow) * lda + schunk * 8;
     const bf16_t* gb = B + (size_t)(n0 + srow) * ldb + schunk * 8;
     const bf16_t* nga = A + (size_t)(nm0 + srow) * lda + schunk * 8;
     const bf16_t* ngb = B + (size_t)(nn0 + srow) * ldb + schunk * 8;
-    const int sw = (l31 >> 1) & 7;
-    const int aofs = (128 * wm + l31) * 128, bofs = 32768 + (64 * wn + l31) * 128;
+    const int sw = (l15 >> 1) & 7;
+    const int aofs = (128 * wm + l15) * 128, bofs = 32768 + (64 * wn + l15) * 128;
     char* sdst = smem + w * 1024;
 #define GEMM_STAGE(pa, pb, buf, kt_) do { _Pragma("unroll") for (int i = 0; i < 4; ++i) { \
         GLDS16(pa + (size_t)i * 64 * lda + (kt_) * 64, sdst + (buf) * 65536 + i * 8192); \
@@ -217,30 +225,30 @@
         else if (has_next) GEMM_STAGE(nga, ngb, cur ^ 1, 0);
         const char* sb = smem + cur * 65536;
 #pragma unroll
-        for (int ks = 0; ks < 4; ++ks) {
-            const int co = ((2 * ks + hh) ^ sw) << 4;
-            bf16x8 af[4], bf[2];
-#pragma unroll
-            for (int mi = 0; mi < 4; ++mi) af[mi] = *(const bf16x8*)(sb + aofs + mi * 4096 + co);
-#pragma unroll
-            for (int ni = 0; ni < 2; ++ni) bf[ni] = *(const bf16x8*)(sb + bofs + ni * 4096 + co);
-#pragma unroll
-            for (int mi = 0; mi < 4; ++mi)
-#pragma unroll
-                for (int ni = 0; ni < 2; ++ni) acc[mi][ni] = SWAP ? MFMA32(af[mi], bf[ni], acc[mi][ni]) : MFMA32(bf[ni], af[mi], acc[mi][ni]);
+        for (int kk = 0; kk < 2; ++kk) {
+            const int co = ((4 * kk + q) ^ sw) << 4;
+            bf16x8 af[8], bf[4];
+#pragma unroll
+            for (int mi = 0; mi < 8; ++mi) af[mi] = *(const bf16x8*)(sb + aofs + mi * 2048 + co);
+#pragma unroll
+            for (int ni = 0; ni < 4; ++ni) bf[ni] = *(const bf16x8*)(sb + bofs + ni * 2048 + co);
+#pragma unroll
+            for (int mi = 0; mi < 8; ++mi)
+#pragma unroll
+                for (int ni = 0; ni < 4; ++ni) acc[mi][ni] = SWAP ? MFMA16(af[mi], bf[ni], acc[mi][ni]) : MFMA16(bf[ni], af[mi], acc[mi][ni]);
         }
         asm volatile("s_waitcnt vmcnt(0)" ::: "memory");
         __syncthreads();
     }
 #undef GEMM_STAGE
 #pragma unroll
-    for (int mi = 0; mi < 4; ++mi)
-#pragma unroll
-        for (int ni = 0; ni < 2; ++ni) {
-            if constexpr (SWAP) epi.vt(m0 + 128 * wm + 32 * mi + 4 * hh, n0 + 64 * wn + 32 * ni + l31, acc[mi][ni]);
-            else epi(m0 + 128 * wm + 32 * mi + l31, n0 + 64 * wn + 32 * ni, acc[mi][ni], hh);
-            asm volatile("" ::: "memory");
-        }
+    for (int mi = 0; mi < 8; ++mi) {
+        if constexpr (SWAP) {
+#pragma unroll
+            for (int ni = 0; ni < 4; ++ni) epi.vt(m0 + 128 * wm + 16 * mi + 4 * q, n0 + 64 * wn + 16 * ni + l15, acc[mi][ni]);
+        } else epi(m0 + 128 * wm + 16 * mi + l15, n0 + 64 * wn, acc[mi], q);
+        asm volatile("" ::: "memory");
+    }
 }
 
 DI void tile_map(int id, int MT, int NTl, int& mt, int& nt) {
@@ -252,14 +260,21 @@
     mt = (patch * 4 + mo) * 8 + x;
 }
 
+DI void tile_map_in(int id, int& mt, int& nt) {
+    if (id < 8448) { tile_map(id, 256, 33, mt, nt); return; }
+    const int id2 = id - 8448, k = id2 >> 3;
+    mt = 256 + (id2 & 7);
+    nt = k < 8 ? 4 + k : k < 10 ? 14 + (k - 8) : k < 14 ? 16 + (k - 10) : 32;
+}
 template <bool VSWAP, class Epi>
 DI void gemm_phase_ex(const bf16_t* A, int lda, const bf16_t* B, int ldb, int K, int MT, int NTl, char* smem, Epi& epi, int bid, int nblk) {
-    const int total = MT * NTl;
+    const int total = VSWAP ? 8448 + 120 : MT * NTl;
     bool first = true;
     for (int id = bid; id < total; id += nblk) {
-        int mt, nt, mt2 = 0, nt2 = 0; tile_map(id, MT, NTl, mt, nt);
+        int mt, nt, mt2 = 0, nt2 = 0;
+        if (VSWAP) tile_map_in(id, mt, nt); else tile_map(id, MT, NTl, mt, nt);
         const bool has_next = id + nblk < total;
-        if (has_next) tile_map(id + nblk, MT, NTl, mt2, nt2);
+        if (has_next) { if (VSWAP) tile_map_in(id + nblk, mt2, nt2); else tile_map(id + nblk, MT, NTl, mt2, nt2); }
         if constexpr (VSWAP) { if (Epi::is_vt(nt)) { gemm_tile<true>(A, lda, B, ldb, K, mt * 256, nt * 256, first, has_next, mt2 * 256, nt2 * 256, smem, epi); first = false; continue; } }
         gemm_tile<false>(A, lda, B, ldb, K, mt * 256, nt * 256, first, has_next, mt2 * 256, nt2 * 256, smem, epi);
         first = false;
@@ -282,19 +297,26 @@
     const u32x2 r = __builtin_amdgcn_permlane32_swap(u, u, false, false);
     return __uint_as_float(r[0]) + __uint_as_float(r[1]);
 }
+template <class Epi>
+DI void gemm_panel(const bf16_t* A, int lda, const bf16_t* B, int ldb, int K, int panel, int NTl, char* smem, Epi& epi) {
+    for (int nt = 0; nt < NTl; ++nt)
+        gemm_tile<false>(A, lda, B, ldb, K, panel * 256, nt * 256, nt == 0, nt + 1 < NTl, panel * 256, (nt + 1) * 256, smem, epi);
+}
+
+DI float quad_sum(float v) { v += __shfl_xor(v, 16); v += __shfl_xor(v, 32); return v; }
 struct EpiIn {
     bf16_t *Q, *Kk, *Vt, *gq, *gk, *gvT, *sg, *mg; float* glow; const float* rope; float* kmax;
     static DI bool is_vt(int nt) { return (nt >= 8 && nt < 12) || (nt >= 16 && nt < 20); }
-    DI void vt(int row0, int col, const f32x16& v) const {
+    DI void vt(int row0, int col, const f32x4& v) const {
         int b, t;
         if (row0 < NLAT) { b = row0 >> 13; t = row0 & 8191; } else { const int r2 = row0 - NLAT; b = r2 >> 8; t = TLAT + (r2 & 255); }
         bf16_t* dst;
         if (col < 3072) { const int c = col - 2048; dst = Vt + (size_t)((b * 8 + (c >> 7)) * 128 + (c & 127)) * TKV + t; }
         else { const int c = col - 4096; dst = gvT + (size_t)((b * 4 + (c >> 8)) * 256 + (c & 255)) * TKV + t; }
-#pragma unroll
-        for (int g = 0; g < 4; ++g) { uint2 u; u.x = pk2(v[4 * g], v[4 * g + 1]); u.y = pk2(v[4 * g + 2], v[4 * g + 3]); *(uint2*)(dst + 8 * g) = u; }
-    }
-    DI void operator()(int row, int cb, const f32x16& v, int hh) const {
+        uint2 u; u.x = pk2(v[0], v[1]); u.y = pk2(v[2], v[3]);
+        *(uint2*)dst = u;
+    }
+    DI void operator()(int row, int cb, const f32x4 (&v)[4], int q) const {
         if (cb >= 8224) return;
         const bool lat = row < NLAT;
         int b, t;
@@ -302,46 +324,44 @@
         if (cb < 2048) {
             const bool isq = cb < 1024;
             if (isq && !lat) return;
-            const int c = cb & 1023, head = c >> 7, comp = (c >> 6) & 1, half = (c >> 5) & 1;
-            float o[16];
+            const int c = cb & 1023, head = c >> 7, comp = (c >> 6) & 1;
+            f32x4 o[4];
             if (lat) {
-                const int pos = half ? (t & 63) : (t >> 6);
-                const float* cs = rope + pos * 16; const float* sn = rope + 2048 + pos * 16;
-#pragma unroll
-                for (int g = 0; g < 2; ++g) {
-                    const f32x4 c4 = *(const f32x4*)(cs + 8 * g + 4 * hh), s4 = *(const f32x4*)(sn + 8 * g + 4 * hh);
+#pragma unroll
+                for (int half = 0; half < 2; ++half) {
+                    const int pos = half ? (t & 63) : (t >> 6);
+                    const f32x4 c4 = *(const f32x4*)(rope + pos * 16 + 4 * q), s4 = *(const f32x4*)(rope + 2048 + pos * 16 + 4 * q);
 #pragma unroll
                     for (int j = 0; j < 4; ++j) {
-                        const float x1 = v[4 * g + j], x2 = v[4 * (g + 2) + j];
-                        o[4 * g + j] = x1 * c4[j] - x2 * s4[j];
-                        o[4 * (g + 2) + j] = x2 * c4[j] + x1 * s4[j];
+                        const float x1 = v[2 * half][j], x2 = v[2 * half + 1][j];
+                        o[2 * half][j] = x1 * c4[j] - x2 * s4[j];
+                        o[2 * half + 1][j] = x2 * c4[j] + x1 * s4[j];
                     }
                 }
             } else {
 #pragma unroll
-                for (int e = 0; e < 16; ++e) o[e] = v[e];
+                for (int ni = 0; ni < 4; ++ni) o[ni] = v[ni];
             }
             if (!isq) {
-                float ssq = 0.f;
-#pragma unroll
-                for (int e = 0; e < 16; ++e) ssq += o[e] * o[e];
-                ssq = xhalf_sum(ssq);
-#pragma unroll
-                for (int of = 16; of >= 1; of >>= 1) ssq = fmaxf(ssq, __shfl_xor(ssq, of));
-                if ((threadIdx.x & 63) == 0) atomicMax((unsigned*)(kmax + ((b * 8 + head) * 2 + comp) * 2 + half), __float_as_uint(ssq));
+#pragma unroll
+                for (int half = 0; half < 2; ++half) {
+                    float ssq = 0.f;
+#pragma unroll
+                    for (int j = 0; j < 4; ++j) ssq += o[2 * half][j] * o[2 * half][j] + o[2 * half + 1][j] * o[2 * half + 1][j];
+                    ssq = quad_sum(ssq);
+#pragma unroll
+                    for (int of = 8; of >= 1; of >>= 1) ssq = fmaxf(ssq, __shfl_xor(ssq, of));
+                    if ((threadIdx.x & 63) == 0) atomicMax((unsigned*)(kmax + ((b * 8 + head) * 2 + comp) * 2 + half), __float_as_uint(ssq));
+                }
             }
             const float scl = isq ? 0.125f * 1.4426950408889634f : 1.0f;
             bf16_t* dst = isq ? Q + ((size_t)((b * 8 + head) * 2 + comp) * TLAT + t) * 64 : Kk + ((size_t)((b * 8 + head) * 2 + comp) * TKV + t) * 64;
 #pragma unroll
-            for (int g = 0; g < 4; ++g) {
-                uint2 u; u.x = pk2(o[4 * g] * scl, o[4 * g + 1] * scl); u.y = pk2(o[4 * g + 2] * scl, o[4 * g + 3] * scl);
-                *(uint2*)(dst + 32 * half + 8 * g + 4 * hh) = u;
+            for (int ni = 0; ni < 4; ++ni) {
+                uint2 u; u.x = pk2(o[ni][0] * scl, o[ni][1] * scl); u.y = pk2(o[ni][2] * scl, o[ni][3] * scl);
+                *(uint2*)(dst + 16 * ni + 4 * q) = u;
             }
         } else if (cb < 3072) {
-            const int c = cb - 2048, head = c >> 7, dv0 = c & 127;
-            bf16_t* dst = Vt + (size_t)((b * 8 + head) * 128 + dv0) * TKV + t;
-#pragma unroll
-            for (int e = 0; e < 16; ++e) dst[(size_t)(8 * (e >> 2) + 4 * hh + (e & 3)) * TKV] = bf1(v[e]);
         } else if (cb < 4096) {
             const bool isq = cb < 3584;
             if (isq && !lat) return;
@@ -349,64 +369,60 @@
             const float scl = isq ? 0.08838834764831845f : 1.0f;
             bf16_t* dst = (isq ? gq : gk) + (size_t)row * 512 + c;
 #pragma unroll
-            for (int g = 0; g < 4; ++g) {
-                uint2 u; u.x = pk2(v[4 * g] * scl, v[4 * g + 1] * scl); u.y = pk2(v[4 * g + 2] * scl, v[4 * g + 3] * scl);
-                *(uint2*)(dst + 8 * g + 4 * hh) = u;
+            for (int ni = 0; ni < 4; ++ni) {
+                uint2 u; u.x = pk2(v[ni][0] * scl, v[ni][1] * scl); u.y = pk2(v[ni][2] * scl, v[ni][3] * scl);
+                *(uint2*)(dst + 16 * ni + 4 * q) = u;
             }
         } else if (cb < 5120) {
-            const int c = cb - 4096, head = c >> 8, dv0 = c & 255;
-            bf16_t* dst = gvT + (size_t)((b * 4 + head) * 256 + dv0) * TKV + t;
-#pragma unroll
-            for (int e = 0; e < 16; ++e) dst[(size_t)(8 * (e >> 2) + 4 * hh + (e & 3)) * TKV] = bf1(v[e]);
         } else if (cb < 6144) {
             if (!lat) return;
             bf16_t* dst = sg + (size_t)row * 1024 + (cb - 5120);
 #pragma unroll
-            for (int g = 0; g < 4; ++g) {
+            for (int ni = 0; ni < 4; ++ni) {
                 float s[4];
 #pragma unroll
-                for (int j = 0; j < 4; ++j) { const float xx = v[4 * g + j]; s[j] = xx * sigmoidf_(xx); }
+                for (int j = 0; j < 4; ++j) { const float xx = v[ni][j]; s[j] = xx * sigmoidf_(xx); }
                 uint2 u; u.x = pk2(s[0], s[1]); u.y = pk2(s[2], s[3]);
-                *(uint2*)(dst + 8 * g + 4 * hh) = u;
+                *(uint2*)(dst + 16 * ni + 4 * q) = u;
             }
         } else if (cb < 8192) {
             if (!lat) return;
             bf16_t* dst = mg + (size_t)row * 2048 + (cb - 6144);
 #pragma unroll
-            for (int g = 0; g < 4; ++g) {
-                uint2 u; u.x = pk2(sigmoidf_(v[4 * g]), sigmoidf_(v[4 * g + 1])); u.y = pk2(sigmoidf_(v[4 * g + 2]), sigmoidf_(v[4 * g + 3]));
-                *(uint2*)(dst + 8 * g + 4 * hh) = u;
+            for (int ni = 0; ni < 4; ++ni) {
+                uint2 u; u.x = pk2(sigmoidf_(v[ni][0]), sigmoidf_(v[ni][1])); u.y = pk2(sigmoidf_(v[ni][2]), sigmoidf_(v[ni][3]));
+                *(uint2*)(dst + 16 * ni + 4 * q) = u;
             }
         } else {
             float* dst = glow + (size_t)row * 32;
 #pragma unroll
-            for (int g = 0; g < 4; ++g) { f32x4 u = {v[4 * g], v[4 * g + 1], v[4 * g + 2], v[4 * g + 3]}; *(f32x4*)(dst + 8 * g + 4 * hh) = u; }
+            for (int ni = 0; ni < 2; ++ni) *(f32x4*)(dst + 16 * ni + 4 * q) = v[ni];
         }
     }
 };
 
 struct EpiGate0 {
     bf16_t* mg;
-    DI void operator()(int row, int cb, const f32x16& v, int hh) const {
-#pragma unroll
-        for (int g = 0; g < 4; ++g) {
-            const int col = cb + 8 * g + 4 * hh;
+    DI void operator()(int row, int cb, const f32x4 (&v)[4], int q) const {
+#pragma unroll
+        for (int ni = 0; ni < 4; ++ni) {
+            const int col = cb + 16 * ni + 4 * q;
             const uint2 m = *(const uint2*)(mg + (size_t)row * 2048 + col);
-            uint2 u; u.x = pk2(v[4 * g] * bflo(m.x), v[4 * g + 1] * bfhi(m.x)); u.y = pk2(v[4 * g + 2] * bflo(m.y), v[4 * g + 3] * bfhi(m.y));
+            uint2 u; u.x = pk2(v[ni][0] * bflo(m.x), v[ni][1] * bfhi(m.x)); u.y = pk2(v[ni][2] * bflo(m.y), v[ni][3] * bfhi(m.y));
             *(uint2*)(mg + (size_t)row * 2048 + col) = u;
         }
     }
 };
 struct EpiGate1 {
     bf16_t* Y; const bf16_t* mg;
-    DI void operator()(int row, int cb, const f32x16& v, int hh) const {
-#pragma unroll
-        for (int g = 0; g < 4; ++g) {
-            const int col = cb + 8 * g + 4 * hh;
+    DI void operator()(int row, int cb, const f32x4 (&v)[4], int q) const {
+#pragma unroll
+        for (int ni = 0; ni < 4; ++ni) {
+            const int col = cb + 16 * ni + 4 * q;
             const uint2 m = *(const uint2*)(mg + (size_t)row * 2048 + 1024 + col);
             const uint2 pr = *(const uint2*)(mg + (size_t)row * 2048 + col);
-            uint2 u; u.x = pk2(bflo(pr.x) + v[4 * g] * bflo(m.x), bfhi(pr.x) + v[4 * g + 1] * bfhi(m.x));
-            u.y = pk2(bflo(pr.y) + v[4 * g + 2] * bflo(m.y), bfhi(pr.y) + v[4 * g + 3] * bfhi(m.y));
+            uint2 u; u.x = pk2(bflo(pr.x) + v[ni][0] * bflo(m.x), bfhi(pr.x) + v[ni][1] * bfhi(m.x));
+            u.y = pk2(bflo(pr.y) + v[ni][2] * bflo(m.y), bfhi(pr.y) + v[ni][3] * bfhi(m.y));
             *(uint2*)(Y + (size_t)row * 1024 + col) = u;
         }
     }
@@ -414,14 +430,14 @@
 template <int ACT>
 struct EpiStore {
     bf16_t* O; int ldo;
-    DI void operator()(int row, int cb, const f32x16& v, int hh) const {
-#pragma unroll
-        for (int g = 0; g < 4; ++g) {
+    DI void operator()(int row, int cb, const f32x4 (&v)[4], int q) const {
+#pragma unroll
+        for (int ni = 0; ni < 4; ++ni) {
             float s[4];
 #pragma unroll
-            for (int j = 0; j < 4; ++j) { float xx = v[4 * g + j]; if (ACT == 1) { xx = fmaxf(xx, 0.f); xx = xx * xx; } s[j] = xx; }
+            for (int j = 0; j < 4; ++j) { float xx = v[ni][j]; if (ACT == 1) { xx = fmaxf(xx, 0.f); xx = xx * xx; } s[j] = xx; }
             uint2 u; u.x = pk2(s[0], s[1]); u.y = pk2(s[2], s[3]);
-            *(uint2*)(O + (size_t)row * ldo + cb + 8 * g + 4 * hh) = u;
+            *(uint2*)(O + (size_t)row * ldo + cb + 16 * ni + 4 * q) = u;
         }
     }
 };
@@ -464,11 +480,7 @@
                 const f32x16 Sc = Sn;
                 bf16x8 va[4], vb[4];
 #pragma unroll
-                for (int dt = 0; dt < 4; ++dt) {
-                    const char* vr = sb + 32768 + (32 * dt + l31) * 256;
-                    va[dt] = *(const bf16x8*)(vr + (((4 * sub + hh) ^ vsw) << 4));
-                    vb[dt] = *(const bf16x8*)(vr + (((4 * sub + 2 + hh) ^ vsw) << 4));
-                }
+                for (int dt = 0; dt < 4; ++dt) va[dt] = *(const bf16x8*)(sb + 32768 + (32 * dt + l31) * 256 + (((4 * sub + hh) ^ vsw) << 4));
                 if (sub < 3) {
 #pragma unroll
                     for (int ks = 0; ks < 4; ++ks) kf[ks] = *(const bf16x8*)(skc + (32 * (sub + 1) + krow) * 128 + (((2 * ks + hh) ^ ksw) << 4));
@@ -481,6 +493,9 @@
                 const u32x4 ua = {pk2(pv[0], pv[1]), pk2(pv[2], pv[3]), pk2(pv[4], pv[5]), pk2(pv[6], pv[7])};
                 const u32x4 ub = {pk2(pv[8], pv[9]), pk2(pv[10], pv[11]), pk2(pv[12], pv[13]), pk2(pv[14], pv[15])};
                 const bf16x8 pb0 = __builtin_bit_cast(bf16x8, ua), pb1 = __builtin_bit_cast(bf16x8, ub);
+#pragma unroll
+                for (int dt = 0; dt < 4; ++dt) vb[dt] = *(const bf16x8*)(sb + 32768 + (32 * dt + l31) * 256 + (((4 * sub + 2 + hh) ^ vsw) << 4));
+                __builtin_amdgcn_sched_barrier(0);
                 if (sub < 3) {
                     O[0] = MFMA32(va[0], pb0, O[0]); Sn = MFMA32(kf[0], qf[0], sinit);
                     O[1] = MFMA32(va[1], pb0, O[1]); Sn = MFMA32(kf[1], qf[1], Sn);
@@ -822,13 +837,13 @@
     }
 }
 
-DI void phase_combine(const Params& p) {
+DI void phase_combine(const Params& p, int panel) {
     const int tid = get_tid(), lane = tid & 63, w = tid >> 6;
     const bf16_t* OF = (const bf16_t*)(p.ws + R_OF);
     const bf16_t* OB = (const bf16_t*)(p.ws + R_OB);
     const bf16_t* SG = (const bf16_t*)(p.ws + R_SG);
     bf16_t* Y = (bf16_t*)(p.ws + R_YGLA);
-    for (int row = blockIdx.x * 8 + w; row < NLAT; row += gridDim.x * 8) {
+    for (int row = panel * 256 + w; row < panel * 256 + 256; row += 8) {
         const size_t o = (size_t)row * 1024 + lane * 16;
         const uint4 a0 = *(const uint4*)(OF + o), a1 = *(const uint4*)(OF + o + 8);
         const uint4 b0 = *(const uint4*)(OB + o), b1 = *(const uint4*)(OB + o + 8);
@@ -852,13 +867,13 @@
 }
 
 template <int MODE>
-DI void phase_rows(const Params& p, char* smem) {
+DI void phase_rows(const Params& p, char* smem, int panel) {
     float* md = (float*)smem;
     const int tid = get_tid(), lane = tid & 63, w = tid >> 6;
     const bf16_t* Yin = (const bf16_t*)(p.ws + (MODE == 0 ? R_Y2 : R_Y3));
     bf16_t* H2 = (bf16_t*)(p.ws + R_H2);
     const float* pn = MODE == 0 ? p.post_norm1 : p.post_norm2;
-    for (int tile = blockIdx.x; tile < 256; tile += gridDim.x) {
+    for (int tile = panel; tile == panel; ++tile) {
         const int r = tile >> 5;
         __syncthreads();
         if (MODE == 0) { load_mod(p, r, 2, md); load_mod(p, r, 3, md + 1024); load_mod(p, r, 4, md + 2048); }
@@ -904,9 +919,9 @@
     }
 }
 
-DI void gsync(unsigned* bar, unsigned& epoch) {
+DI void gsync(unsigned* bar, unsigned k) {
     __syncthreads();
-    epoch += gridDim.x;
+    const unsigned epoch = k * gridDim.x;
     if (threadIdx.x == 0) {
         __threadfence();
         atomicAdd(bar, 1u);
@@ -921,52 +936,51 @@
     cg::grid_group grid = cg::this_grid();
     char* ws = p.ws;
     unsigned* bar = (unsigned*)(ws + OFF_BAR);
-    unsigned epoch = 0;
     phase_prep(p, smem);
     grid.sync();
     phase_h(p, smem);
-    gsync(bar, epoch);
+    gsync(bar, 1u);
     {
         EpiIn e; e.Q = (bf16_t*)(ws + R_Q); e.Kk = (bf16_t*)(ws + R_K); e.Vt = (bf16_t*)(ws + R_VT); e.gq = (bf16_t*)(ws + R_GQ); e.gk = (bf16_t*)(ws + R_GK);
         e.gvT = (bf16_t*)(ws + R_GVT); e.sg = (bf16_t*)(ws + R_SG); e.mg = (bf16_t*)p.out; e.glow = (float*)(ws + OFF_GLOW); e.rope = (const float*)(ws + OFF_ROPE); e.kmax = (float*)(ws + OFF_KMAX);
         gemm_phase_ex<true>((const bf16_t*)(ws + R_H), 1024, (const bf16_t*)(ws + OFF_WIN), 1024, 1024, 264, 33, smem, e, blockIdx.x, gridDim.x);
     }
-    gsync(bar, epoch);
+    gsync(bar, 2u);
     phase_attn(p, smem);
-    gsync(bar, epoch);
+    gsync(bar, 3u);
     phase_gate(p, smem);
-    gsync(bar, epoch);
+    gsync(bar, 4u);
     if (blockIdx.x < 64) phase_gla(p, smem);
     else {
         EpiGate0 e0; e0.mg = (bf16_t*)p.out;
         gemm_phase_ex<false>((const bf16_t*)(ws + R_H), 1024, (const bf16_t*)(ws + OFF_WDA), 1024, 1024, 256, 4, smem, e0, blockIdx.x - 64, gridDim.x - 64);
-    }
-    gsync(bar, epoch);
-    phase_combine(p);
-    gsync(bar, epoch);
-    {
-        EpiGate1 e1; e1.Y = (bf16_t*)(ws + R_Y); e1.mg = (const bf16_t*)p.out;
-        gemm_phase((const bf16_t*)(ws + R_YGLA), 1024, (const bf16_t*)(ws + OFF_WGLA), 1024, 1024, 256, 4, smem, e1);
-    }
-    gsync(bar, epoch);
-    {
-        EpiStore<0> e; e.O = (bf16_t*)(ws + R_Y2); e.ldo = 1024;
-        gemm_phase((const bf16_t*)(ws + R_Y), 1024, (const bf16_t*)(ws + OFF_WOUT), 1024, 1024, 256, 4, smem, e);
-    }
-    gsync(bar, epoch);
-    phase_rows<0>(p, smem);
-    gsync(bar, epoch);
-    {
-        EpiStore<1> e; e.O = (bf16_t*)(ws + R_U); e.ldo = 4096;
-        gemm_phase((const bf16_t*)(ws + R_H2), 1024, (const bf16_t*)(ws + OFF_WFF1), 1024, 1024, 256, 16, smem, e);
-    }
-    gsync(bar, epoch);
-    {
-        EpiStore<0> e; e.O = (bf16_t*)(ws + R_Y3); e.ldo = 1024;
-        gemm_phase((const bf16_t*)(ws + R_U), 4096, (const bf16_t*)(ws + OFF_WFF2), 4096, 4096, 256, 4, smem, e);
-    }
-    gsync(bar, epoch);
-    phase_rows<1>(p, smem);
+        const long gsz2 = (long)(gridDim.x - 64) * NT, gtid2 = (long)(blockIdx.x - 64) * NT + get_tid();
+        repack<0>(p.w_bgla, 1024, 1024, (bf16_t*)(ws + OFF_WGLA), 1024, gtid2, gsz2);
+        repack<0>(p.w_out, 1024, 1024, (bf16_t*)(ws + OFF_WOUT), 1024, gtid2, gsz2);
+        repack<0>(p.w_ff1, 1024, 4096, (bf16_t*)(ws + OFF_WFF1), 4096, gtid2, gsz2);
+        repack<0>(p.w_ff2, 4096, 1024, (bf16_t*)(ws + OFF_WFF2), 1024, gtid2, gsz2);
+    }
+    gsync(bar, 5u);
+    for (int panel = blockIdx.x; panel < 256; panel += gridDim.x) phase_combine(p, panel);
+    gsync(bar, 6u);
+    for (int panel = blockIdx.x; panel < 256; panel += gridDim.x) {
+        { EpiGate1 e1; e1.Y = (bf16_t*)(ws + R_Y); e1.mg = (const bf16_t*)p.out;
+          gemm_panel((const bf16_t*)(ws + R_YGLA), 1024, (const bf16_t*)(ws + OFF_WGLA), 1024, 1024, panel, 4, smem, e1); }
+        __syncthreads();
+        { EpiStore<0> e; e.O = (bf16_t*)(ws + R_Y2); e.ldo = 1024;
+          gemm_panel((const bf16_t*)(ws + R_Y), 1024, (const bf16_t*)(ws + OFF_WOUT), 1024, 1024, panel, 4, smem, e); }
+        __syncthreads();
+        phase_rows<0>(p, smem, panel);
+        __syncthreads();
+        { EpiStore<1> e; e.O = (bf16_t*)(ws + R_U); e.ldo = 4096;
+          gemm_panel((const bf16_t*)(ws + R_H2), 1024, (const bf16_t*)(ws + OFF_WFF1), 1024, 1024, panel, 16, smem, e); }
+        __syncthreads();
+        { EpiStore<0> e; e.O = (bf16_t*)(ws + R_Y3); e.ldo = 1024;
+          gemm_panel((const bf16_t*)(ws + R_U), 4096, (const bf16_t*)(ws + OFF_WFF2), 4096, 4096, panel, 4, smem, e); }
+        __syncthreads();
+        phase_rows<1>(p, smem, panel);
+        __syncthreads();
+    }
 }
 
 extern "C" void kernel_launch(void* const* d_in, const int* in_sizes, int n_in, void* d_out, int out_size, void* d_ws, size_t ws_size, hipStream_t stream) {
```

Measured after the change: 8.525 ms. No clear change (-1.6%).
